# Kernel tuning notes

Hardware: AMD Instinct MI355X
Metric: run time of the kernel (lower is better)

The kernel has to match this reference:

```python
"""Two consecutive layers of a hybrid causal decoder (post-norm DeepNorm, NoPE), run for a prompt group and a sample group with shared weights.

Layer 0 (even): one combined input projection whose columns feed two parallel head groups:
  A: Conformer convolution branch: GLU -> causal depthwise conv (width 31) -> LayerNorm over channels -> swish
  B: RWKV-7 time mixing: token shift, data-dependent decay, vector-valued in-context update of a 64x64 state per head,
     per-head GroupNorm, r*k bonus term
  Each branch is multiplied by SiLU of its own gate columns; outputs are concatenated -> one output projection.
Layer 1 (odd): mixer C, dilated sliding-window attention, three head groups (window, dilation) = (128,1), (512,4), (2048,16);
  query t reads t, t-d, t-2d, ... down to t-window; group outputs merged per head slot with softmax-denominator weights;
  SiLU gate; output projection.
Every layer: x <- LayerNorm(ALPHA * x + mixer(x)).

Inputs
  x_prompt (BATCH, SEQ, D_MODEL), x_sample (DEC_BATCH, DEC_SEQ, D_MODEL)
  state_conv  (N_EVEN, DEC_BATCH, CONV_W-1, A_WIDTH)          last 30 GLU rows (depthwise conv input)
  state_shift (N_EVEN, DEC_BATCH, D_MODEL)                     last layer-input row (RWKV token shift)
  state_wkv   (N_EVEN, DEC_BATCH, B_HEADS, B_HEAD, B_HEAD)     RWKV-7 matrix state [value, key]
  cache_kv_w128 / cache_kv_w512 / cache_kv_w2048
              (N_ODD, DEC_BATCH, min(W, PAST_LEN), 2, C_HEADS, C_HEAD)   last W key/value rows per group
  followed by the weights.
Returns (y_prompt (BATCH,SEQ,D), y_sample (DEC_BATCH,DEC_SEQ,D),
  conv_p (N_EVEN,BATCH,30,A_WIDTH), conv_s (N_EVEN,DEC_BATCH,30,A_WIDTH),
  shift_p (N_EVEN,BATCH,D), shift_s (N_EVEN,DEC_BATCH,D),
  wkv_p (N_EVEN,BATCH,H,N,N), wkv_s (N_EVEN,DEC_BATCH,H,N,N),
  kv128_p (N_ODD,BATCH,min(128,SEQ),2,Hc,hd), kv128_s (N_ODD,DEC_BATCH,min(128,PAST_LEN),2,Hc,hd),
  kv512_p, kv512_s, kv2048_p, kv2048_s  likewise)
"""
import jax, jax.numpy as jnp
from jax import lax
import numpy as np

D_MODEL = 1024
BATCH = 1
SEQ = 16384
DEPTH = 2
DEC_BATCH = 32
DEC_SEQ = 4
PAST_LEN = 16384

N_EVEN = (DEPTH + 1) // 2
N_ODD = DEPTH // 2
ALPHA = (2.0 * DEPTH) ** 0.25
BETA = (8.0 * DEPTH) ** -0.25
LN_EPS = 1e-5

A_WIDTH = D_MODEL // 2
CONV_W = 31

B_WIDTH = D_MODEL // 2
B_HEAD = 64
B_HEADS = B_WIDTH // B_HEAD
DECAY_LORA = 32
A_LORA = 32
LNX_EPS = 64e-5

C_HEAD = 64
C_HEADS = D_MODEL // 128
C_GROUPS = ((128, 1), (512, 4), (2048, 16))
N_G = len(C_GROUPS)
C_GW = C_HEADS * C_HEAD

EVEN_SHIFT = 3 * B_WIDTH + DECAY_LORA + A_LORA
EVEN_COLS = EVEN_SHIFT + 3 * A_WIDTH + B_WIDTH
EVEN_SHIFT_SPLITS = [B_WIDTH, 2 * B_WIDTH, 3 * B_WIDTH, 3 * B_WIDTH + DECAY_LORA]
EVEN_REST_SPLITS = [A_WIDTH, 2 * A_WIDTH, 3 * A_WIDTH]
ODD_COLS = 3 * N_G * C_GW + C_GW
ODD_SPLITS = [N_G * C_GW, 2 * N_G * C_GW, 3 * N_G * C_GW]


def layer_norm(x, g, b, eps=LN_EPS):
    xf = x.astype(jnp.float32)
    mu = xf.mean(-1, keepdims=True)
    var = jnp.square(xf - mu).mean(-1, keepdims=True)
    return ((xf - mu) * lax.rsqrt(var + eps) * g + b).astype(x.dtype)


def wkv_step(S, inp):
    r, w, k, v, kk, a = inp
    sa = jnp.einsum('bhij,bhj->bhi', S, -kk)
    S = S * w[:, :, None, :] + sa[..., :, None] * (kk * a)[..., None, :] + v[..., :, None] * k[..., None, :]
    return S, jnp.einsum('bhij,bhj->bhi', S, r)


def even_mixer(x, conv_buf, shift_prev, wkv, w_in, conv_w, conv_b, cln_g, cln_b, mu, w0, w2, a0, a2,
               k_k, k_a, r_k, lnx_g, lnx_b, w_out):
    Bn, T, _ = x.shape
    f32 = jnp.float32
    p = x @ w_in
    p_sh, p_rest = p[..., :EVEN_SHIFT], p[..., EVEN_SHIFT:]
    p0 = shift_prev.astype(x.dtype) @ w_in[:, :EVEN_SHIFT]
    p_prev = jnp.concatenate([p0[:, None], p_sh[:, :-1]], axis=1)
    p_sh = p_sh + (p_prev - p_sh) * mu
    r, k, v, wd, ad = jnp.split(p_sh, EVEN_SHIFT_SPLITS, axis=-1)
    a_val, a_glu, a_gate, b_gate = jnp.split(p_rest, EVEN_REST_SPLITS, axis=-1)

    u = a_val * jax.nn.sigmoid(a_glu)
    u_ext = jnp.concatenate([conv_buf.astype(u.dtype), u], axis=1)
    c = lax.conv_general_dilated(u_ext, conv_w[:, None, :].astype(u.dtype), window_strides=(1,),
                                 padding='VALID', dimension_numbers=('NWC', 'WIO', 'NWC'),
                                 feature_group_count=A_WIDTH) + conv_b
    new_conv = u_ext[:, -(CONV_W - 1):]
    y_a = jax.nn.silu(layer_norm(c, cln_g, cln_b)) * jax.nn.silu(a_gate)

    heads = lambda z: z.astype(f32).reshape(Bn, T, B_HEADS, B_HEAD)
    w_log = -jax.nn.softplus(-(w0 + jnp.tanh(wd) @ w2).astype(f32)) - 0.5
    decay = jnp.exp(-jnp.exp(w_log))
    a = jax.nn.sigmoid((a0 + ad @ a2).astype(f32))
    kk = heads(k * k_k)
    kk = kk / jnp.maximum(jnp.sqrt(jnp.sum(kk * kk, -1, keepdims=True)), 1e-12)
    k_mod = k.astype(f32) * (1.0 + (a - 1.0) * k_a)
    rh, wh, kh, vh, ah = heads(r), heads(decay), heads(k_mod), heads(v), heads(a)
    xs = tuple(jnp.moveaxis(z, 1, 0) for z in (rh, wh, kh, vh, kk, ah))
    S_final, o = lax.scan(wkv_step, wkv.astype(f32), xs)
    o = jnp.moveaxis(o, 0, 1)
    om = o.mean(-1, keepdims=True)
    ov = jnp.square(o - om).mean(-1, keepdims=True)
    o = ((o - om) * lax.rsqrt(ov + LNX_EPS)).reshape(Bn, T, B_WIDTH) * lnx_g + lnx_b
    bonus = (jnp.sum(rh * kh * r_k, -1, keepdims=True) * vh).reshape(Bn, T, B_WIDTH)
    y_b = ((o + bonus) * jax.nn.silu(b_gate.astype(f32))).astype(x.dtype)

    y = jnp.concatenate([y_a, y_b], axis=-1) @ w_out
    return y, new_conv, x[:, -1], S_final


def band_dilated_attention(q, k, v, window, dil):
    Bn, T, H, hd = q.shape
    span = window // dil
    L = T // dil
    nb = -(-L // span)
    Lp = nb * span

    def classes(z):
        z = z.reshape(Bn, L, dil, H, hd).transpose(0, 2, 1, 3, 4).reshape(Bn * dil, L, H, hd)
        z = jnp.pad(z, ((0, 0), (0, Lp - L), (0, 0), (0, 0)))
        return z.reshape(Bn * dil, nb, span, H, hd)

    def band(z):
        prev = jnp.pad(z[:, :-1], ((0, 0), (1, 0), (0, 0), (0, 0), (0, 0)))
        return jnp.concatenate([prev, z], axis=2)

    qb = classes(q)
    kb, vb = band(classes(k)), band(classes(v))
    s = jnp.einsum('nbqhd,nbkhd->nbhqk', qb, kb).astype(jnp.float32) * (hd ** -0.5)
    qi = np.arange(span)[:, None]
    ki = np.arange(2 * span)[None, :]
    in_band = (ki >= qi) & (ki <= qi + span)
    mask = np.where(np.arange(nb)[:, None, None] == 0, in_band & (ki >= span), in_band)
    s = jnp.where(mask[None, :, None], s, -jnp.inf)
    lse = jax.nn.logsumexp(s, axis=-1)
    pr = jnp.exp(s - lse[..., None])
    o = jnp.einsum('nbhqk,nbkhd->nbqhd', pr, vb.astype(jnp.float32))
    o = o.reshape(Bn, dil, Lp, H, hd)[:, :, :L].transpose(0, 2, 1, 3, 4).reshape(Bn, T, H, hd)
    lse = lse.transpose(0, 1, 3, 2).reshape(Bn, dil, Lp, H)[:, :, :L].transpose(0, 2, 1, 3).reshape(Bn, T, H)
    return o, lse


def gathered_dilated_attention(q, kv_ext, window, dil, n_buf):
    S, hd = q.shape[1], q.shape[-1]
    span = window // dil
    idx = n_buf + np.arange(S)[:, None] - dil * np.arange(span + 1)[None, :]
    valid = idx >= 0
    g = kv_ext[:, np.maximum(idx, 0)]
    s = jnp.einsum('bshd,bsjhd->bshj', q, g[:, :, :, 0]).astype(jnp.float32) * (hd ** -0.5)
    s = jnp.where(valid[None, :, None, :], s, -jnp.inf)
    lse = jax.nn.logsumexp(s, axis=-1)
    pr = jnp.exp(s - lse[..., None])
    o = jnp.einsum('bshj,bsjhd->bshd', pr, g[:, :, :, 1].astype(jnp.float32))
    return o, lse


def odd_mixer(x, bufs, w_in, w_out):
    Bn, T, _ = x.shape
    p = x @ w_in
    q, k, v, gate = jnp.split(p, ODD_SPLITS, axis=-1)
    q = q.reshape(Bn, T, N_G, C_HEADS, C_HEAD)
    k = k.reshape(Bn, T, N_G, C_HEADS, C_HEAD)
    v = v.reshape(Bn, T, N_G, C_HEADS, C_HEAD)
    outs, lses, new = [], [], []
    for gi, (win, dil) in enumerate(C_GROUPS):
        kv = jnp.stack([k[:, :, gi], v[:, :, gi]], axis=2)
        if bufs is None:
            o, lse = band_dilated_attention(q[:, :, gi], k[:, :, gi], v[:, :, gi], win, dil)
            new.append(kv[:, -min(win, T):])
        else:
            buf = bufs[gi].astype(kv.dtype)
            n_buf = buf.shape[1]
            ext = jnp.concatenate([buf, kv], axis=1)
            o, lse = gathered_dilated_attention(q[:, :, gi], ext, win, dil, n_buf)
            new.append(ext[:, -n_buf:])
        outs.append(o)
        lses.append(lse)
    wts = jax.nn.softmax(jnp.stack(lses, 0), axis=0)
    o = jnp.einsum('gbth,gbthd->bthd', wts, jnp.stack(outs, 0))
    y = (o.reshape(Bn, T, C_GW) * jax.nn.silu(gate.astype(jnp.float32))).astype(x.dtype) @ w_out
    return y, new


def setup_inputs(seed: int = 0) -> dict:
    key = jax.random.key(seed)
    ks = iter(jax.random.split(key, 40))
    nrm = lambda shape, scale=1.0: scale * jax.random.normal(next(ks), shape, jnp.float32)
    lb = [min(w, PAST_LEN) for w, _ in C_GROUPS]
    return {
        'x_prompt': nrm((BATCH, SEQ, D_MODEL)),
        'x_sample': nrm((DEC_BATCH, DEC_SEQ, D_MODEL)),
        'state_conv': nrm((N_EVEN, DEC_BATCH, CONV_W - 1, A_WIDTH), 0.5),
        'state_shift': nrm((N_EVEN, DEC_BATCH, D_MODEL)),
        'state_wkv': nrm((N_EVEN, DEC_BATCH, B_HEADS, B_HEAD, B_HEAD), 0.3),
        'cache_kv_w128': nrm((N_ODD, DEC_BATCH, lb[0], 2, C_HEADS, C_HEAD)),
        'cache_kv_w512': nrm((N_ODD, DEC_BATCH, lb[1], 2, C_HEADS, C_HEAD)),
        'cache_kv_w2048': nrm((N_ODD, DEC_BATCH, lb[2], 2, C_HEADS, C_HEAD)),
        'w_in_even': nrm((N_EVEN, D_MODEL, EVEN_COLS), D_MODEL ** -0.5),
        'conv_w': nrm((N_EVEN, CONV_W, A_WIDTH), CONV_W ** -0.5),
        'conv_b': nrm((N_EVEN, A_WIDTH), 0.02),
        'conv_ln_g': 1.0 + nrm((N_EVEN, A_WIDTH), 0.05),
        'conv_ln_b': nrm((N_EVEN, A_WIDTH), 0.02),
        'mu_shift': jax.random.uniform(next(ks), (N_EVEN, EVEN_SHIFT), jnp.float32),
        'w0': jnp.linspace(-6.0, -1.0, B_WIDTH, dtype=jnp.float32) + nrm((N_EVEN, B_WIDTH), 0.1),
        'w2': nrm((N_EVEN, DECAY_LORA, B_WIDTH), 0.1 * DECAY_LORA ** -0.5),
        'a0': nrm((N_EVEN, B_WIDTH), 0.1),
        'a2': nrm((N_EVEN, A_LORA, B_WIDTH), 0.5 * A_LORA ** -0.5),
        'k_k': 0.85 + nrm((N_EVEN, B_WIDTH), 0.05),
        'k_a': 1.0 + nrm((N_EVEN, B_WIDTH), 0.05),
        'r_k': nrm((N_EVEN, B_HEADS, B_HEAD), 0.1),
        'lnx_g': 1.0 + nrm((N_EVEN, B_WIDTH), 0.05),
        'lnx_b': nrm((N_EVEN, B_WIDTH), 0.02),
        'w_out_even': nrm((N_EVEN, A_WIDTH + B_WIDTH, D_MODEL), BETA * (A_WIDTH + B_WIDTH) ** -0.5),
        'w_in_odd': nrm((N_ODD, D_MODEL, ODD_COLS), D_MODEL ** -0.5),
        'w_out_odd': nrm((N_ODD, C_GW, D_MODEL), BETA * C_GW ** -0.5),
        'ln_g': 1.0 + nrm((DEPTH, D_MODEL), 0.05),
        'ln_b': nrm((DEPTH, D_MODEL), 0.02),
    }


def reference(x_prompt, x_sample, state_conv, state_shift, state_wkv, cache_kv_w128, cache_kv_w512,
              cache_kv_w2048, w_in_even, conv_w, conv_b, conv_ln_g, conv_ln_b, mu_shift, w0, w2, a0, a2,
              k_k, k_a, r_k, lnx_g, lnx_b, w_out_even, w_in_odd, w_out_odd, ln_g, ln_b):
    xp, xs = x_prompt, x_sample
    nbp = xp.shape[0]
    caches = (cache_kv_w128, cache_kv_w512, cache_kv_w2048)
    conv_p, conv_s, shift_p, shift_s, wkv_p, wkv_s = [], [], [], [], [], []
    kv_p = [[] for _ in C_GROUPS]
    kv_s = [[] for _ in C_GROUPS]
    for l in range(DEPTH):
        i = l // 2
        if l % 2 == 0:
            ev = (w_in_even[i], conv_w[i], conv_b[i], conv_ln_g[i], conv_ln_b[i], mu_shift[i], w0[i], w2[i],
                  a0[i], a2[i], k_k[i], k_a[i], r_k[i], lnx_g[i], lnx_b[i], w_out_even[i])
            yp, cp, sp, wp = even_mixer(xp, jnp.zeros((nbp, CONV_W - 1, A_WIDTH), xp.dtype),
                                        jnp.zeros((nbp, D_MODEL), xp.dtype),
                                        jnp.zeros((nbp, B_HEADS, B_HEAD, B_HEAD), jnp.float32), *ev)
            ys, cs, ss, ws = even_mixer(xs, state_conv[i], state_shift[i], state_wkv[i], *ev)
            conv_p.append(cp); conv_s.append(cs)
            shift_p.append(sp); shift_s.append(ss)
            wkv_p.append(wp); wkv_s.append(ws)
        else:
            yp, newp = odd_mixer(xp, None, w_in_odd[i], w_out_odd[i])
            ys, news = odd_mixer(xs, tuple(c[i] for c in caches), w_in_odd[i], w_out_odd[i])
            for gi in range(N_G):
                kv_p[gi].append(newp[gi]); kv_s[gi].append(news[gi])
        xp = layer_norm(ALPHA * xp + yp, ln_g[l], ln_b[l])
        xs = layer_norm(ALPHA * xs + ys, ln_g[l], ln_b[l])
    return (xp, xs,
            jnp.stack(conv_p), jnp.stack(conv_s),
            jnp.stack(shift_p), jnp.stack(shift_s),
            jnp.stack(wkv_p), jnp.stack(wkv_s),
            jnp.stack(kv_p[0]), jnp.stack(kv_s[0]),
            jnp.stack(kv_p[1]), jnp.stack(kv_s[1]),
            jnp.stack(kv_p[2]), jnp.stack(kv_s[2]))
```

## Files before the change

### kernel.hip

```cpp
#include <hip/hip_runtime.h>
#include <hip/hip_bf16.h>
#include <hip/hip_cooperative_groups.h>
#include <cstdio>
namespace cg = cooperative_groups;

#ifndef MEGA
#define MEGA 1
#endif
#ifndef REPMASK
#define REPMASK 0
#endif

typedef __attribute__((ext_vector_type(8))) short bf16x8;
typedef __attribute__((ext_vector_type(4))) float f32x4;
typedef unsigned short u16;
#define DEVI __device__ __forceinline__

constexpr int T = 16384;
constexpr int NS = 128;
constexpr int MT = T + NS;
constexpr int MX = MT + 32;
constexpr int MP = 16640;
constexpr int EC = 3648, ECP = 3712, OC = 5120;
constexpr float ALPHA = 1.41421356237f;
constexpr int SCAN_STRIDE = MT * 512;
constexpr int SMEM_BYTES = 61440;

struct Params {
  const float *x_prompt, *x_sample, *state_conv, *state_shift, *state_wkv, *cache0, *cache1, *cache2;
  const float *w_in_even, *conv_w, *conv_b, *cln_g, *cln_b, *mu, *w0, *w2, *a0, *a2, *k_k, *k_a, *r_k,
      *lnx_g, *lnx_b, *w_out_even, *w_in_odd, *w_out_odd, *ln_g, *ln_b;
  float *y_prompt, *y_sample, *conv_p, *conv_s, *shift_p, *shift_s, *wkv_p, *wkv_s, *kvp0, *kvs0, *kvp1, *kvs1,
      *kvp2, *kvs2;
  u16 *Xb, *WinE, *WoutE, *WinO, *WoutO, *Y, *X1b, *O2;
  float *Z, *X1, *P, *scan, *U, *Oraw, *AO, *LSE, *Gbuf, *Hbuf, *Sst;
  u16* QKVG;
  unsigned* bar;
};

DEVI u16 f2bf(float f) {
  unsigned u = __float_as_uint(f);
  u += 0x7fffu + ((u >> 16) & 1u);
  return (u16)(u >> 16);
}
template <int CTRL> DEVI float dppf(float x) {
  return __builtin_bit_cast(float, __builtin_amdgcn_mov_dpp(__builtin_bit_cast(int, x), CTRL, 0xf, 0xf, true));
}
DEVI float row16_sum(float x) {
  x += dppf<0x128>(x);
  x += dppf<0x124>(x);
  x += dppf<0x4E>(x);
  x += dppf<0xB1>(x);
  return x;
}
DEVI float row16_max(float x) {
  x = fmaxf(x, dppf<0x128>(x));
  x = fmaxf(x, dppf<0x124>(x));
  x = fmaxf(x, dppf<0x4E>(x));
  x = fmaxf(x, dppf<0xB1>(x));
  return x;
}
DEVI float wave_sum(float v) {
  v = row16_sum(v);
  v += __shfl_xor(v, 16);
  v += __shfl_xor(v, 32);
  return v;
}
DEVI float wave_max(float v) {
  v = row16_max(v);
  v = fmaxf(v, __shfl_xor(v, 16));
  v = fmaxf(v, __shfl_xor(v, 32));
  return v;
}
DEVI float frcp(float x) { return __builtin_amdgcn_rcpf(x); }
DEVI float sigmoidf_(float x) { return frcp(1.f + __expf(-x)); }
DEVI float siluf_(float x) { return x * frcp(1.f + __expf(-x)); }
DEVI int prev_row(int row) {
  if (row < T) return row - 1;
  int q = row - T;
  if (q & 3) return row - 1;
  return MT + (q >> 2);
}

__device__ void transpose_tile(const float* __restrict__ W, u16* __restrict__ Wt, int K, int N, int tk, int tn,
                               float* lds) {
  const int tid = threadIdx.x;
  const int k0 = tk * 64, n0 = tn * 64;
  __syncthreads();
  for (int e = tid; e < 4096; e += 256) {
    int kk = e >> 6, nn = e & 63;
    int n = n0 + nn;
    lds[kk * 65 + nn] = (n < N) ? W[(long)(k0 + kk) * N + n] : 0.f;
  }
  __syncthreads();
  for (int e = tid; e < 4096; e += 256) {
    int nn = e >> 6, kk = e & 63;
    Wt[(long)(n0 + nn) * K + k0 + kk] = f2bf(lds[kk * 65 + nn]);
  }
}

template <int W>
__device__ void copy_cache(const float* __restrict__ src, float* __restrict__ dst, int bid, int nb) {
  constexpr int per_b = (W - 4) * 256;
  constexpr int total = 32 * per_b;
  const float4* s4 = (const float4*)src;
  float4* d4 = (float4*)dst;
  const int stride = nb * 256;
  for (int i = bid * 256 + threadIdx.x; i < total; i += 4 * stride) {
    float4 v[4];
    int o[4];
#pragma unroll
    for (int k = 0; k < 4; ++k) {
      const int idx = i + k * stride;
      const int ii = min(idx, total - 1);
      const int b = ii / per_b, rem = ii - b * per_b;
      o[k] = idx < total ? b * (W * 256) + rem : -1;
      v[k] = s4[b * (W * 256) + rem + 1024];
    }
#pragma unroll
    for (int k = 0; k < 4; ++k)
      if (o[k] >= 0) d4[o[k]] = v[k];
  }
}

__device__ void phaseA(const Params& p, int bid, int nb, char* smem) {
  const int tid = threadIdx.x;
  {
    const long total = (long)MP * 256;
    for (long i = (long)bid * 256 + tid; i < total; i += (long)nb * 256) {
      int row = (int)(i >> 8), c4 = (int)(i & 255);
      float4 v = make_float4(0.f, 0.f, 0.f, 0.f);
      if (row < T) v = ((const float4*)p.x_prompt)[(long)row * 256 + c4];
      else if (row < MT) v = ((const float4*)p.x_sample)[(long)(row - T) * 256 + c4];
      else if (row < MX) v = ((const float4*)p.state_shift)[(long)(row - MT) * 256 + c4];
      ushort4 o;
      o.x = f2bf(v.x); o.y = f2bf(v.y); o.z = f2bf(v.z); o.w = f2bf(v.w);
      ((ushort4*)p.Xb)[i] = o;
    }
  }
  {
    const int n0 = 16 * 58, n1 = n0 + 16 * 16, n2 = n1 + 16 * 80, n3 = n2 + 8 * 16;
    for (int t = bid; t < n3; t += nb) {
      if (t < n0) transpose_tile(p.w_in_even, p.WinE, 1024, EC, t % 16, t / 16, (float*)smem);
      else if (t < n1) transpose_tile(p.w_out_even, p.WoutE, 1024, 1024, (t - n0) % 16, (t - n0) / 16, (float*)smem);
      else if (t < n2) transpose_tile(p.w_in_odd, p.WinO, 1024, OC, (t - n1) % 16, (t - n1) / 16, (float*)smem);
      else transpose_tile(p.w_out_odd, p.WoutO, 512, 1024, (t - n2) % 8, (t - n2) / 8, (float*)smem);
    }
  }
  for (int i = bid * 256 + tid; i < 30 * 512; i += nb * 256) p.U[i - 30 * 512] = 0.f;
  for (int i = bid * 256 + tid; i < 1024 + 32 * 1024; i += nb * 256) {
    if (i < 1024) p.shift_p[i] = p.x_prompt[(long)(T - 1) * 1024 + i];
    else {
      int q = i - 1024, b = q >> 10, c = q & 1023;
      p.shift_s[q] = p.x_sample[(long)(b * 4 + 3) * 1024 + c];
    }
  }
}

template <int EPI>
__device__ void gemm_phase(const u16* __restrict__ A, const u16* __restrict__ Bt, int K, int nM, int nN,
                           float* __restrict__ C, int ldc, const float* __restrict__ res0,
                           const float* __restrict__ res1, int bid, int nb, char* smem) {
  u16* sA = (u16*)smem;
  u16* sB = sA + 2 * 5120;
  const int tid = threadIdx.x, lane = tid & 63, w = tid >> 6, wm = w >> 1, wn = w & 1;
  const int lr = lane & 15, lq = lane >> 4;
  const int ntiles = nM * nN, nk = K / 32;
  const int r0 = tid >> 2, kc = tid & 3;
  const int so0 = r0 * 40 + kc * 8, so1 = so0 + 64 * 40;
  for (int tile = bid; tile < ntiles; tile += nb) {
    int nig = 8 * nN, gid = tile / nig, fm = gid * 8, gsz = min(nM - fm, 8);
    int tm = fm + ((tile % nig) % gsz), tn = (tile % nig) / gsz;
    const u16* a0p = A + (long)(tm * 128 + r0) * K + kc * 8;
    const u16* a1p = a0p + 64L * K;
    const u16* b0p = Bt + (long)(tn * 128 + r0) * K + kc * 8;
    const u16* b1p = b0p + 64L * K;
    uint4 ea0 = *(const uint4*)a0p, ea1 = *(const uint4*)a1p, eb0 = *(const uint4*)b0p, eb1 = *(const uint4*)b1p;
    uint4 oa0 = *(const uint4*)(a0p + 32), oa1 = *(const uint4*)(a1p + 32), ob0 = *(const uint4*)(b0p + 32),
          ob1 = *(const uint4*)(b1p + 32);
    f32x4 acc[4][4];
#pragma unroll
    for (int mi = 0; mi < 4; ++mi)
#pragma unroll
      for (int ni = 0; ni < 4; ++ni) acc[mi][ni] = (f32x4){0.f, 0.f, 0.f, 0.f};
    __syncthreads();
    *(uint4*)&sA[so0] = ea0; *(uint4*)&sA[so1] = ea1; *(uint4*)&sB[so0] = eb0; *(uint4*)&sB[so1] = eb1;
    __syncthreads();
    auto compute = [&](int buf) {
      const u16* cA = sA + buf * 5120;
      const u16* cB = sB + buf * 5120;
      bf16x8 af[4], bfr[4];
#pragma unroll
      for (int mi = 0; mi < 4; ++mi) af[mi] = *(const bf16x8*)&cA[(wm * 64 + mi * 16 + lr) * 40 + lq * 8];
#pragma unroll
      for (int ni = 0; ni < 4; ++ni) bfr[ni] = *(const bf16x8*)&cB[(wn * 64 + ni * 16 + lr) * 40 + lq * 8];
#pragma unroll
      for (int mi = 0; mi < 4; ++mi)
#pragma unroll
        for (int ni = 0; ni < 4; ++ni)
          acc[mi][ni] = __builtin_amdgcn_mfma_f32_16x16x32_bf16(af[mi], bfr[ni], acc[mi][ni], 0, 0, 0);
    };
    for (int kt = 0; kt < nk; kt += 2) {
      {
        const int kn = min(kt + 2, nk - 1) * 32;
        ea0 = *(const uint4*)(a0p + kn); ea1 = *(const uint4*)(a1p + kn);
        eb0 = *(const uint4*)(b0p + kn); eb1 = *(const uint4*)(b1p + kn);
      }
      __builtin_amdgcn_sched_barrier(0);
      compute(0);
      __builtin_amdgcn_sched_barrier(0);
      *(uint4*)&sA[5120 + so0] = oa0; *(uint4*)&sA[5120 + so1] = oa1;
      *(uint4*)&sB[5120 + so0] = ob0; *(uint4*)&sB[5120 + so1] = ob1;
      __syncthreads();
      {
        const int kn = min(kt + 3, nk - 1) * 32;
        oa0 = *(const uint4*)(a0p + kn); oa1 = *(const uint4*)(a1p + kn);
        ob0 = *(const uint4*)(b0p + kn); ob1 = *(const uint4*)(b1p + kn);
      }
      __builtin_amdgcn_sched_barrier(0);
      compute(1);
      __builtin_amdgcn_sched_barrier(0);
      *(uint4*)&sA[so0] = ea0; *(uint4*)&sA[so1] = ea1; *(uint4*)&sB[so0] = eb0; *(uint4*)&sB[so1] = eb1;
      __syncthreads();
    }
#pragma unroll
    for (int mi = 0; mi < 4; ++mi) {
#pragma unroll
      for (int j = 0; j < 4; ++j) {
        const int row = tm * 128 + wm * 64 + mi * 16 + lq * 4 + j;
        const int col = tn * 128 + wn * 64 + lr;
        float* cp = C + (long)row * ldc + col;
        if (EPI == 2) {
          u16* cb = (u16*)C + (long)row * ldc + col;
          const float sc = (tn * 128 < 1536) ? 0.125f : 1.f;
#pragma unroll
          for (int ni = 0; ni < 4; ++ni) cb[ni * 16] = f2bf(acc[mi][ni][j] * sc);
        } else if (EPI == 1) {
          const float* rp = (row < T ? res0 + (long)row * 1024 : res1 + (long)(row - T) * 1024) + col;
#pragma unroll
          for (int ni = 0; ni < 4; ++ni) cp[ni * 16] = acc[mi][ni][j] + ALPHA * rp[ni * 16];
        } else {
#pragma unroll
          for (int ni = 0; ni < 4; ++ni) cp[ni * 16] = acc[mi][ni][j];
        }
      }
      asm volatile("" ::: "memory");
    }
  }
}

template <int EPI>
__device__ void gemm_big(const u16* __restrict__ A, const u16* __restrict__ Bt, int K, int nM, int nN,
                         float* __restrict__ C, int ldc, int bid, int nb, char* smem) {
  u16* sA = (u16*)smem;
  u16* sB = sA + 2 * 10240;
  const int tid = threadIdx.x, lane = tid & 63, w = tid >> 6, wm = w >> 1, wn = w & 1;
  const int lr = lane & 15, lq = lane >> 4;
  const int ntiles = nM * nN, nk = K / 32;
  const int r0 = tid >> 2, kc = tid & 3;
  const int so = r0 * 40 + kc * 8;
  for (int tile = bid; tile < ntiles; tile += nb) {
    int nig = 8 * nN, gid = tile / nig, fm = gid * 8, gsz = min(nM - fm, 8);
    int tm = fm + ((tile % nig) % gsz), tn = (tile % nig) / gsz;
    const u16* ap = A + (long)(tm * 256 + r0) * K + kc * 8;
    const u16* bp = Bt + (long)(tn * 128 + r0) * K + kc * 8;
    uint4 ra0 = *(const uint4*)ap, ra1 = *(const uint4*)(ap + 64L * K), ra2 = *(const uint4*)(ap + 128L * K),
          ra3 = *(const uint4*)(ap + 192L * K);
    uint4 rb0 = *(const uint4*)bp, rb1 = *(const uint4*)(bp + 64L * K);
    f32x4 acc[8][4];
#pragma unroll
    for (int mi = 0; mi < 8; ++mi)
#pragma unroll
      for (int ni = 0; ni < 4; ++ni) acc[mi][ni] = (f32x4){0.f, 0.f, 0.f, 0.f};
    __syncthreads();
    *(uint4*)&sA[so] = ra0; *(uint4*)&sA[so + 2560] = ra1; *(uint4*)&sA[so + 5120] = ra2; *(uint4*)&sA[so + 7680] = ra3;
    *(uint4*)&sB[so] = rb0; *(uint4*)&sB[so + 2560] = rb1;
    __syncthreads();
    for (int kt = 0; kt < nk; ++kt) {
      const int buf = kt & 1;
      {
        const int kn = min(kt + 1, nk - 1) * 32;
        ra0 = *(const uint4*)(ap + kn); ra1 = *(const uint4*)(ap + 64L * K + kn);
        ra2 = *(const uint4*)(ap + 128L * K + kn); ra3 = *(const uint4*)(ap + 192L * K + kn);
        rb0 = *(const uint4*)(bp + kn); rb1 = *(const uint4*)(bp + 64L * K + kn);
      }
      __builtin_amdgcn_sched_barrier(0);
      const u16* cA = sA + buf * 10240;
      const u16* cB = sB + buf * 5120;
      bf16x8 bfr[4];
#pragma unroll
      for (int ni = 0; ni < 4; ++ni) bfr[ni] = *(const bf16x8*)&cB[(wn * 64 + ni * 16 + lr) * 40 + lq * 8];
#pragma unroll
      for (int mi = 0; mi < 8; ++mi) {
        const bf16x8 af = *(const bf16x8*)&cA[(wm * 128 + mi * 16 + lr) * 40 + lq * 8];
#pragma unroll
        for (int ni = 0; ni < 4; ++ni)
          acc[mi][ni] = __builtin_amdgcn_mfma_f32_16x16x32_bf16(af, bfr[ni], acc[mi][ni], 0, 0, 0);
      }
      __builtin_amdgcn_sched_barrier(0);
      {
        u16* nA = sA + (buf ^ 1) * 10240;
        u16* nB = sB + (buf ^ 1) * 5120;
        *(uint4*)&nA[so] = ra0; *(uint4*)&nA[so + 2560] = ra1; *(uint4*)&nA[so + 5120] = ra2; *(uint4*)&nA[so + 7680] = ra3;
        *(uint4*)&nB[so] = rb0; *(uint4*)&nB[so + 2560] = rb1;
      }
      __syncthreads();
    }
#pragma unroll
    for (int mi = 0; mi < 8; ++mi) {
#pragma unroll
      for (int j = 0; j < 4; ++j) {
        const int row = tm * 256 + wm * 128 + mi * 16 + lq * 4 + j;
        const int col = tn * 128 + wn * 64 + lr;
        if (EPI == 2) {
          u16* cb = (u16*)C + (long)row * ldc + col;
          const float sc = (tn * 128 < 1536) ? 0.125f : 1.f;
#pragma unroll
          for (int ni = 0; ni < 4; ++ni) cb[ni * 16] = f2bf(acc[mi][ni][j] * sc);
        } else {
          float* cp = C + (long)row * ldc + col;
#pragma unroll
          for (int ni = 0; ni < 4; ++ni) cp[ni * 16] = acc[mi][ni][j];
        }
      }
      asm volatile("" ::: "memory");
    }
  }
}

__device__ void phaseC(const Params& p, int bid, int nb, char* smem) {
  float* lwd = (float*)smem;
  float* lad = lwd + 256;
  const int tid = threadIdx.x;
  const float* __restrict__ P = p.P;
#pragma unroll 1
  for (int half = 0; half < 2; ++half) {
    const int c = tid + half * 256;
    float w2c[32], a2c[32];
#pragma unroll
    for (int l = 0; l < 32; ++l) { w2c[l] = p.w2[l * 512 + c]; a2c[l] = p.a2[l * 512 + c]; }
    const float w0c = p.w0[c], a0c = p.a0[c];
    const float mur = p.mu[c], muk = p.mu[512 + c], muv = p.mu[1024 + c];
    const float kkc = p.k_k[c], kac = p.k_a[c];
    const float mwa = p.mu[1536 + (tid & 63)];
    for (int it = bid; it < MT / 8; it += nb) {
      const int row0 = it * 8;
      __syncthreads();
#pragma unroll
      for (int e = tid; e < 512; e += 256) {
        int r = e >> 6, cc = e & 63;
        int row = row0 + r, prow = prev_row(row);
        float cur = P[(long)row * ECP + 1536 + cc];
        float prv = prow >= 0 ? P[(long)prow * ECP + 1536 + cc] : 0.f;
        float val = cur + (prv - cur) * mwa;
        if (cc < 32) lwd[r * 32 + cc] = 1.f - 2.f * frcp(1.f + __expf(2.f * val));
        else lad[r * 32 + cc - 32] = val;
      }
      __syncthreads();
#pragma unroll 2
      for (int r = 0; r < 8; ++r) {
        const int row = row0 + r, prow = prev_row(row);
        const float* pc = P + (long)row * ECP;
        const float cr = pc[c], ck = pc[512 + c], cv = pc[1024 + c], cval = pc[1600 + c], cglu = pc[2112 + c];
        float pr = 0.f, pk = 0.f, pv = 0.f;
        if (prow >= 0) { const float* pp = P + (long)prow * ECP; pr = pp[c]; pk = pp[512 + c]; pv = pp[1024 + c]; }
        float aw = w0c, aa = a0c;
#pragma unroll
        for (int l4 = 0; l4 < 8; ++l4) {
          const float4 x = *(const float4*)&lwd[r * 32 + l4 * 4];
          const float4 y = *(const float4*)&lad[r * 32 + l4 * 4];
          aw += x.x * w2c[l4 * 4] + x.y * w2c[l4 * 4 + 1] + x.z * w2c[l4 * 4 + 2] + x.w * w2c[l4 * 4 + 3];
          aa += y.x * a2c[l4 * 4] + y.y * a2c[l4 * 4 + 1] + y.z * a2c[l4 * 4 + 2] + y.w * a2c[l4 * 4 + 3];
        }
        float rr = cr + (pr - cr) * mur, kx = ck + (pk - ck) * muk, vv = cv + (pv - cv) * muv;
        float z = -aw;
        float sp = fmaxf(z, 0.f) + __logf(1.f + __expf(-fabsf(z)));
        float decay = __expf(-__expf(-sp - 0.5f));
        float a = sigmoidf_(aa);
        float kkv = kx * kkc;
        float ss = wave_sum(kkv * kkv);
        kkv = kkv * fminf(__builtin_amdgcn_rsqf(ss), 1e12f);
        float kmod = kx * (1.f + (a - 1.f) * kac);
        float* so = p.scan + (long)row * 3072 + c;
        so[0] = rr;
        so[512] = decay;
        so[1024] = kmod;
        so[1536] = vv;
        so[2048] = kkv;
        so[2560] = -(kkv * a);
        p.U[(long)row * 512 + c] = cval * sigmoidf_(cglu);
      }
    }
  }
}

typedef float f2 __attribute__((ext_vector_type(2)));
constexpr int CH = 128;
constexpr int NCH = T / CH;
DEVI float row8_sum(float x) {
  x += dppf<0x141>(x);
  x += dppf<0x4E>(x);
  x += dppf<0xB1>(x);
  return x;
}
template <int R, bool P1>
__device__ void scan_chunk(const Params& p, int h, int row0, int nsteps, const float* __restrict__ init,
                           float* __restrict__ fin0, float* __restrict__ fin1, char* smem) {
  constexpr bool OUT = !P1;
  float* buf = (float*)smem;
  const int tid = threadIdx.x, lane = tid & 63, w = tid >> 6, cg = lane & 7, rg = lane >> 3;
  const int rowb = w * 8 * R + rg * R, j0 = cg * 8;
  const bool isG = P1 && (rowb >= 64);
  const int ib = rowb & 63;
  f2 S[R][4];
#pragma unroll
  for (int rr = 0; rr < R; ++rr) {
    if (!P1) {
      float4 t0 = *(const float4*)(init + (ib + rr) * 64 + j0), t1 = *(const float4*)(init + (ib + rr) * 64 + j0 + 4);
      S[rr][0] = (f2){t0.x, t0.y}; S[rr][1] = (f2){t0.z, t0.w};
      S[rr][2] = (f2){t1.x, t1.y}; S[rr][3] = (f2){t1.z, t1.w};
    } else {
      int d = isG ? ib + rr - j0 : -1;
#pragma unroll
      for (int q = 0; q < 4; ++q) S[rr][q] = (f2){d == 2 * q ? 1.f : 0.f, d == 2 * q + 1 ? 1.f : 0.f};
    }
  }
  const int nch = (nsteps + 15) >> 4;
  const float* __restrict__ sc = p.scan;
  float4 pre[6];
  __syncthreads();
#pragma unroll
  for (int q = 0; q < 6; ++q) {
    int e = tid + q * 256, st = e / 96, rem = e - st * 96, a = rem >> 4, f4 = rem & 15;
    pre[q] = make_float4(0.f, 0.f, 0.f, 0.f);
    if (st < nsteps) pre[q] = *(const float4*)(sc + (long)(row0 + st) * 3072 + a * 512 + h * 64 + f4 * 4);
  }
#pragma unroll
  for (int q = 0; q < 6; ++q) *(float4*)(buf + (tid + q * 256) * 4) = pre[q];
  __syncthreads();
  for (int c = 0; c < nch; ++c) {
    const int s0 = c * 16;
    const int n = min(16, nsteps - s0);
    if (c + 1 < nch) {
#pragma unroll
      for (int q = 0; q < 6; ++q) {
        int e = tid + q * 256, st = e / 96, rem = e - st * 96, a = rem >> 4, f4 = rem & 15;
        int gs = s0 + 16 + st;
        pre[q] = make_float4(0.f, 0.f, 0.f, 0.f);
        if (gs < nsteps) pre[q] = *(const float4*)(sc + (long)(row0 + gs) * 3072 + a * 512 + h * 64 + f4 * 4);
      }
    }
    const float* cb = buf + (c & 1) * 6144;
    for (int s = 0; s < n; ++s) {
      const float* L = cb + s * 384;
      f2 wv[4], kv[4], kkv[4], nbv[4], rv[4];
      {
        const float4 a = *(const float4*)(L + 64 + j0), b = *(const float4*)(L + 64 + j0 + 4);
        wv[0] = (f2){a.x, a.y}; wv[1] = (f2){a.z, a.w}; wv[2] = (f2){b.x, b.y}; wv[3] = (f2){b.z, b.w};
      }
      {
        const float4 a = *(const float4*)(L + 128 + j0), b = *(const float4*)(L + 128 + j0 + 4);
        kv[0] = (f2){a.x, a.y}; kv[1] = (f2){a.z, a.w}; kv[2] = (f2){b.x, b.y}; kv[3] = (f2){b.z, b.w};
      }
      {
        const float4 a = *(const float4*)(L + 256 + j0), b = *(const float4*)(L + 256 + j0 + 4);
        kkv[0] = (f2){a.x, a.y}; kkv[1] = (f2){a.z, a.w}; kkv[2] = (f2){b.x, b.y}; kkv[3] = (f2){b.z, b.w};
      }
      {
        const float4 a = *(const float4*)(L + 320 + j0), b = *(const float4*)(L + 320 + j0 + 4);
        nbv[0] = (f2){a.x, a.y}; nbv[1] = (f2){a.z, a.w}; nbv[2] = (f2){b.x, b.y}; nbv[3] = (f2){b.z, b.w};
      }
      if (OUT) {
        const float4 a = *(const float4*)(L + j0), b = *(const float4*)(L + j0 + 4);
        rv[0] = (f2){a.x, a.y}; rv[1] = (f2){a.z, a.w}; rv[2] = (f2){b.x, b.y}; rv[3] = (f2){b.z, b.w};
      }
      float vi[R];
      if (R == 4) {
        const float4 t = *(const float4*)(L + 192 + ib);
        vi[0] = t.x; vi[1] = t.y; vi[2] = t.z; vi[R - 1] = t.w;
      } else {
        const float2 t = *(const float2*)(L + 192 + ib);
        vi[0] = t.x; vi[1] = t.y;
      }
      float o[R];
#pragma unroll
      for (int rr = 0; rr < R; ++rr) {
        f2 t = S[rr][0] * kkv[0] + S[rr][1] * kkv[1] + S[rr][2] * kkv[2] + S[rr][3] * kkv[3];
        const float sum = row8_sum(t.x + t.y);
        if (isG) {
#pragma unroll
          for (int q = 0; q < 4; ++q) S[rr][q] = S[rr][q] * wv[q] + nbv[q] * sum;
        } else {
#pragma unroll
          for (int q = 0; q < 4; ++q) S[rr][q] = S[rr][q] * wv[q] + (kv[q] * vi[rr] + nbv[q] * sum);
        }
        if (OUT) {
          f2 t2 = S[rr][0] * rv[0] + S[rr][1] * rv[1] + S[rr][2] * rv[2] + S[rr][3] * rv[3];
          o[rr] = row8_sum(t2.x + t2.y);
        }
      }
      if (OUT && cg == 0) {
        float* op = buf + 12288 + s * 64 + ib;
        if (R == 4) *(float4*)op = make_float4(o[0], o[1], o[2], o[R - 1]);
        else *(float2*)op = make_float2(o[0], o[1]);
      }
    }
    if (OUT) {
      __syncthreads();
      const int tk = tid >> 4, ch = (tid & 15) * 4;
      if (tk < n) {
        const float4 o4 = *(const float4*)(buf + 12288 + tk * 64 + ch);
        const float mean = row16_sum(o4.x + o4.y + o4.z + o4.w) * (1.f / 64.f);
        const float d0 = o4.x - mean, d1 = o4.y - mean, d2 = o4.z - mean, d3 = o4.w - mean;
        const float rstd = rsqrtf(row16_sum(d0 * d0 + d1 * d1 + d2 * d2 + d3 * d3) * (1.f / 64.f) + 64e-5f);
        const float* L = cb + tk * 384;
        const float4 r4 = *(const float4*)(L + ch), k4 = *(const float4*)(L + 128 + ch), v4 = *(const float4*)(L + 192 + ch);
        const float4 rk4 = *(const float4*)(p.r_k + h * 64 + ch);
        const float4 lg = *(const float4*)(p.lnx_g + h * 64 + ch), lb = *(const float4*)(p.lnx_b + h * 64 + ch);
        const float bsum = row16_sum(r4.x * k4.x * rk4.x + r4.y * k4.y * rk4.y + r4.z * k4.z * rk4.z + r4.w * k4.w * rk4.w);
        const long row = row0 + s0 + tk;
        const float4 gt = *(const float4*)(p.P + row * ECP + 3136 + h * 64 + ch);
        ushort4 ob;
        ob.x = f2bf((d0 * rstd * lg.x + lb.x + bsum * v4.x) * siluf_(gt.x));
        ob.y = f2bf((d1 * rstd * lg.y + lb.y + bsum * v4.y) * siluf_(gt.y));
        ob.z = f2bf((d2 * rstd * lg.z + lb.z + bsum * v4.z) * siluf_(gt.z));
        ob.w = f2bf((d3 * rstd * lg.w + lb.w + bsum * v4.w) * siluf_(gt.w));
        *(ushort4*)(p.Y + row * 1024 + 512 + h * 64 + ch) = ob;
      }
    }
    if (c + 1 < nch) {
      float* nbuf = buf + ((c + 1) & 1) * 6144;
#pragma unroll
      for (int q = 0; q < 6; ++q) *(float4*)(nbuf + (tid + q * 256) * 4) = pre[q];
    }
    __syncthreads();
  }
  float* fin = isG ? fin1 : fin0;
  if (fin) {
#pragma unroll
    for (int rr = 0; rr < R; ++rr) {
      *(float4*)(fin + (ib + rr) * 64 + j0) = make_float4(S[rr][0].x, S[rr][0].y, S[rr][1].x, S[rr][1].y);
      *(float4*)(fin + (ib + rr) * 64 + j0 + 4) = make_float4(S[rr][2].x, S[rr][2].y, S[rr][3].x, S[rr][3].y);
    }
  }
}

#define P2_LOAD(G, HV, cc) { const int c_ = min((cc), NCH - 1); \
    _Pragma("unroll") for (int u = 0; u < 16; ++u) G[u] = Gh[(long)c_ * 4096 + (q * 16 + u) * 64 + j]; \
    HV = *(const float2*)(Hh + (long)c_ * 4096 + (i0 + oi) * 64 + oj); }
#define P2_STEP(G, HV, cc) { \
    *(float2*)(Sh + (long)(cc) * 4096 + (i0 + oi) * 64 + oj) = make_float2(s0, s1); \
    sS[oj * 8 + oi] = s0; sS[(oj + 1) * 8 + oi] = s1; \
    __syncthreads(); \
    float acc[8]; \
    _Pragma("unroll") for (int i = 0; i < 8; ++i) acc[i] = 0.f; \
    _Pragma("unroll") for (int u = 0; u < 16; ++u) { \
      const int jp = q * 16 + u; \
      const float4 sa = *(const float4*)(sS + jp * 8), sb = *(const float4*)(sS + jp * 8 + 4); \
      acc[0] += sa.x * G[u]; acc[1] += sa.y * G[u]; acc[2] += sa.z * G[u]; acc[3] += sa.w * G[u]; \
      acc[4] += sb.x * G[u]; acc[5] += sb.y * G[u]; acc[6] += sb.z * G[u]; acc[7] += sb.w * G[u]; } \
    _Pragma("unroll") for (int i = 0; i < 8; ++i) red[(q * 8 + i) * 64 + j] = acc[i]; \
    __syncthreads(); \
    s0 = HV.x; s1 = HV.y; \
    _Pragma("unroll") for (int qq = 0; qq < 4; ++qq) { \
      const float2 rv = *(const float2*)(red + (qq * 8 + oi) * 64 + oj); s0 += rv.x; s1 += rv.y; } }
__device__ void scan_pass2(const Params& p, int item, char* smem) {
  float* sS = (float*)smem;
  float* red = sS + 512;
  const int tid = threadIdx.x, q = tid >> 6, j = tid & 63;
  const int h = item >> 3, i0 = (item & 7) * 8;
  const int oi = tid >> 5, oj = (tid & 31) * 2;
  float s0 = 0.f, s1 = 0.f;
  const float* Gh = p.Gbuf + (long)h * NCH * 4096;
  const float* Hh = p.Hbuf + (long)h * NCH * 4096;
  float* Sh = p.Sst + (long)h * NCH * 4096;
  float g0[16], g1[16], g2[16], g3[16];
  float2 h0, h1, h2, h3;
  P2_LOAD(g0, h0, 0) P2_LOAD(g1, h1, 1) P2_LOAD(g2, h2, 2)
  __syncthreads();
  for (int c = 0; c < NCH; c += 4) {
    P2_LOAD(g3, h3, c + 3) P2_STEP(g0, h0, c)
    P2_LOAD(g0, h0, c + 4) P2_STEP(g1, h1, c + 1)
    P2_LOAD(g1, h1, c + 5) P2_STEP(g2, h2, c + 2)
    P2_LOAD(g2, h2, c + 6) P2_STEP(g3, h3, c + 3)
  }
  *(float2*)(p.wkv_p + h * 4096 + (i0 + oi) * 64 + oj) = make_float2(s0, s1);
}

DEVI void conv4(const Params& p, int row0, int ch, float& a0, float& a1, float& a2, float& a3) {
  const bool prm = row0 < T;
  const int b = (row0 - T) >> 2;
  const float* pb = p.U + (long)(row0 - 30) * 512 + ch;
  const float* pa = prm ? pb : p.state_conv + (long)(b * 30) * 512 + ch;
  float u[34];
  const float cb = p.conv_b[ch];
  a0 = cb; a1 = cb; a2 = cb; a3 = cb;
#pragma unroll
  for (int e = 0; e < 19; ++e) u[e] = pa[e * 512];
#pragma unroll
  for (int j = 0; j < 16; ++j) {
    const float wv = p.conv_w[j * 512 + ch];
    a0 += wv * u[j]; a1 += wv * u[j + 1]; a2 += wv * u[j + 2]; a3 += wv * u[j + 3];
  }
  asm volatile("" ::: "memory");
#pragma unroll
  for (int e = 19; e < 34; ++e) u[e] = (e < 30 ? pa : pb)[e * 512];
#pragma unroll
  for (int j = 16; j < 31; ++j) {
    const float wv = p.conv_w[j * 512 + ch];
    a0 += wv * u[j]; a1 += wv * u[j + 1]; a2 += wv * u[j + 2]; a3 += wv * u[j + 3];
  }
}
__device__ void conv_item(const Params& p, int grp, char* smem) {
  float* red = (float*)smem;
  const int tid = threadIdx.x, lane = tid & 63, w = tid >> 6;
  const int row0 = grp * 4;
  float acc[2][4];
  conv4(p, row0, tid, acc[0][0], acc[0][1], acc[0][2], acc[0][3]);
  asm volatile("" ::: "memory");
  conv4(p, row0, tid + 256, acc[1][0], acc[1][1], acc[1][2], acc[1][3]);
  float s[4];
#pragma unroll
  for (int r = 0; r < 4; ++r) s[r] = wave_sum(acc[0][r] + acc[1][r]);
  __syncthreads();
  if (lane == 0) { red[w * 4 + 0] = s[0]; red[w * 4 + 1] = s[1]; red[w * 4 + 2] = s[2]; red[w * 4 + 3] = s[3]; }
  __syncthreads();
  float mean[4];
#pragma unroll
  for (int r = 0; r < 4; ++r) mean[r] = (red[r] + red[4 + r] + red[8 + r] + red[12 + r]) * (1.f / 512.f);
#pragma unroll
  for (int r = 0; r < 4; ++r) {
    float d0 = acc[0][r] - mean[r], d1 = acc[1][r] - mean[r];
    s[r] = wave_sum(d0 * d0 + d1 * d1);
  }
  __syncthreads();
  if (lane == 0) { red[w * 4 + 0] = s[0]; red[w * 4 + 1] = s[1]; red[w * 4 + 2] = s[2]; red[w * 4 + 3] = s[3]; }
  __syncthreads();
#pragma unroll
  for (int hh = 0; hh < 2; ++hh) {
    const int ch = tid + hh * 256;
    const float lg = p.cln_g[ch], lb = p.cln_b[ch];
#pragma unroll
    for (int r = 0; r < 4; ++r) {
      float var = (red[r] + red[4 + r] + red[8 + r] + red[12 + r]) * (1.f / 512.f);
      float rstd = rsqrtf(var + 1e-5f);
      float y = (acc[hh][r] - mean[r]) * rstd * lg + lb;
      float gate = p.P[(long)(row0 + r) * ECP + 2624 + ch];
      p.Y[(long)(row0 + r) * 1024 + ch] = f2bf(siluf_(y) * siluf_(gate));
    }
  }
}

__device__ void phaseD1(const Params& p, int bid, int nb, char* smem) {
  for (int it = bid; it < 8 * NCH; it += nb) {
    const int h = it / NCH, c = it - h * NCH;
    scan_chunk<4, true>(p, h, c * CH, CH, nullptr, p.Hbuf + (long)it * 4096, p.Gbuf + (long)it * 4096, smem);
  }
  for (int it = bid; it < 256; it += nb) {
    const int b = it >> 3, h = it & 7;
    scan_chunk<2, false>(p, h, T + b * 4, 4, p.state_wkv + (long)it * 4096, p.wkv_s + (long)it * 4096, nullptr, smem);
  }
  for (int g = bid; g < MT / 4; g += nb) conv_item(p, g, smem);
}
__device__ void phaseD2(const Params& p, int bid, int nb, char* smem) {
  if (bid < 64) { scan_pass2(p, bid, smem); return; }
  copy_cache<128>(p.cache0, p.kvs0, bid - 64, nb - 64);
  copy_cache<512>(p.cache1, p.kvs1, bid - 64, nb - 64);
  copy_cache<2048>(p.cache2, p.kvs2, bid - 64, nb - 64);
}
__device__ void phaseD3(const Params& p, int bid, int nb, char* smem) {
  for (int it = bid; it < 8 * NCH; it += nb) {
    const int h = it / NCH, c = it - h * NCH;
    scan_chunk<2, false>(p, h, c * CH, CH, p.Sst + (long)it * 4096, nullptr, nullptr, smem);
  }
}

__device__ void conv_state_out(const Params& p, int bid, int nb) {
  for (int i = bid * 256 + threadIdx.x; i < 15360 + 491520; i += nb * 256) {
    if (i < 15360) p.conv_p[i] = p.U[(long)(T - 30) * 512 + i];
    else {
      int q = i - 15360, b = q / 15360, rem = q - b * 15360, r = rem >> 9, ch = rem & 511;
      p.conv_s[q] = r < 26 ? p.state_conv[(long)(b * 30 + r + 4) * 512 + ch] : p.U[(long)(T + b * 4 + r - 26) * 512 + ch];
    }
  }
}

__device__ void ln_phase(const float* __restrict__ Z, const float* res0, const float* res1,
                         const float* __restrict__ g, const float* __restrict__ bta,
                         float* out0, float* out1, u16* outb, int bid, int nb) {
  const int lane = threadIdx.x & 63, w = threadIdx.x >> 6;
  for (int row = bid * 4 + w; row < MT; row += nb * 4) {
    const float4* z4 = (const float4*)(Z + (long)row * 1024);
    float4 v[4];
    float s = 0.f;
    const float4* r4 =(const float4*)(row < T ? res0 + (long)row * 1024 : res1 + (long)(row - T) * 1024);
#pragma unroll
    for (int i = 0; i < 4; ++i) {
      float4 z = z4[lane + i * 64], r = r4[lane + i * 64];
      v[i].x = z.x + ALPHA * r.x; v[i].y = z.y + ALPHA * r.y; v[i].z = z.z + ALPHA * r.z; v[i].w = z.w + ALPHA * r.w;
      s += v[i].x + v[i].y + v[i].z + v[i].w;
    }
    float mean = wave_sum(s) * (1.f / 1024.f);
    float q = 0.f;
#pragma unroll
    for (int i = 0; i < 4; ++i) {
      float a = v[i].x - mean, b = v[i].y - mean, c = v[i].z - mean, d = v[i].w - mean;
      q += a * a + b * b + c * c + d * d;
    }
    float rstd = rsqrtf(wave_sum(q) * (1.f / 1024.f) + 1e-5f);
    float* op = row < T ? out0 + (long)row * 1024 : out1 + (long)(row - T) * 1024;
#pragma unroll
    for (int i = 0; i < 4; ++i) {
      float4 gg = ((const float4*)g)[lane + i * 64], bb = ((const float4*)bta)[lane + i * 64];
      float4 o;
      o.x = (v[i].x - mean) * rstd * gg.x + bb.x;
      o.y = (v[i].y - mean) * rstd * gg.y + bb.y;
      o.z = (v[i].z - mean) * rstd * gg.z + bb.z;
      o.w = (v[i].w - mean) * rstd * gg.w + bb.w;
      ((float4*)op)[lane + i * 64] = o;
      if (outb) {
        ushort4 ob;
        ob.x = f2bf(o.x); ob.y = f2bf(o.y); ob.z = f2bf(o.z); ob.w = f2bf(o.w);
        ((ushort4*)(outb + (long)row * 1024))[lane + i * 64] = ob;
      }
    }
  }
}

DEVI float bf2f(u16 v) { return __uint_as_float((unsigned)v << 16); }
struct AttnItem { int g, dil, h, c, l0, qoff; };
DEVI AttnItem attn_decode(int item) {
  AttnItem a;
  a.g = item >> 11;
  const int rem = item & 2047;
  a.dil = a.g == 0 ? 1 : (a.g == 1 ? 4 : 16);
  const int nlb = (T / a.dil) >> 6;
  a.h = rem & 7;
  const int cl = rem >> 3;
  a.c = cl / nlb;
  a.l0 = (cl - a.c * nlb) * 64;
  a.qoff = a.g * 512 + a.h * 64;
  return a;
}
DEVI void attn_load_qk(const Params& p, const AttnItem& a, uint4& rq0, uint4& rq1, uint4 (&rk)[6]) {
  const int tid = threadIdx.x;
  const u16* __restrict__ Q = p.QKVG;
  {
    const int row = tid >> 3, cc = tid & 7;
    rq0 = *(const uint4*)(Q + ((long)(a.l0 + row) * a.dil + a.c) * OC + a.qoff + cc * 8);
    rq1 = *(const uint4*)(Q + ((long)(a.l0 + row + 32) * a.dil + a.c) * OC + a.qoff + cc * 8);
  }
#pragma unroll
  for (int i = 0; i < 6; ++i) {
    const int ch = tid + i * 256, row = ch >> 3, cc = ch & 7;
    const int lp = a.l0 - 128 + row;
    rk[i] = make_uint4(0u, 0u, 0u, 0u);
    if (lp >= 0) rk[i] = *(const uint4*)(Q + ((long)lp * a.dil + a.c) * OC + 1536 + a.qoff + cc * 8);
  }
}
DEVI void attn_load_v(const Params& p, const AttnItem& a, uint4 (&rv)[8]) {
  const int tid = threadIdx.x;
  const u16* __restrict__ Q = p.QKVG;
#pragma unroll
  for (int i = 0; i < 2; ++i) {
    const int task = tid + i * 256, kq = task >> 3, dq = task & 7;
#pragma unroll
    for (int u = 0; u < 4; ++u) {
      const int ki = kq * 4 + u, lp = a.l0 - 128 + ki;
      rv[i * 4 + u] = make_uint4(0u, 0u, 0u, 0u);
      if (task < 416 && ki < 192 && lp >= 0)
        rv[i * 4 + u] = *(const uint4*)(Q + ((long)lp * a.dil + a.c) * OC + 3072 + a.qoff + dq * 8);
    }
  }
}
DEVI unsigned pk_lo(unsigned a, unsigned b) { return (a & 0xffffu) | (b << 16); }
DEVI unsigned pk_hi(unsigned a, unsigned b) { return (a >> 16) | (b & 0xffff0000u); }
DEVI void attn_store_v(u16* sVt, const uint4 (&rv)[8]) {
  const int tid = threadIdx.x;
#pragma unroll
  for (int i = 0; i < 2; ++i) {
    const int task = tid + i * 256, kq = task >> 3, dq = task & 7;
    if (task < 416) {
      const uint4 v0 = rv[i * 4], v1 = rv[i * 4 + 1], v2 = rv[i * 4 + 2], v3 = rv[i * 4 + 3];
      u16* base = sVt + (dq * 8) * 208 + kq * 4;
      *(uint2*)(base + 0 * 208) = make_uint2(pk_lo(v0.x, v1.x), pk_lo(v2.x, v3.x));
      *(uint2*)(base + 1 * 208) = make_uint2(pk_hi(v0.x, v1.x), pk_hi(v2.x, v3.x));
      *(uint2*)(base + 2 * 208) = make_uint2(pk_lo(v0.y, v1.y), pk_lo(v2.y, v3.y));
      *(uint2*)(base + 3 * 208) = make_uint2(pk_hi(v0.y, v1.y), pk_hi(v2.y, v3.y));
      *(uint2*)(base + 4 * 208) = make_uint2(pk_lo(v0.z, v1.z), pk_lo(v2.z, v3.z));
      *(uint2*)(base + 5 * 208) = make_uint2(pk_hi(v0.z, v1.z), pk_hi(v2.z, v3.z));
      *(uint2*)(base + 6 * 208) = make_uint2(pk_lo(v0.w, v1.w), pk_lo(v2.w, v3.w));
      *(uint2*)(base + 7 * 208) = make_uint2(pk_hi(v0.w, v1.w), pk_hi(v2.w, v3.w));
    }
  }
}

__device__ void attn_prompt_phase(const Params& p, int bid, int nb, char* smem) {
  u16* sQ = (u16*)smem;
  u16* sK = sQ + 64 * 72;
  u16* sVt = sK;
  u16* sP = sK + 192 * 72;
  const int tid = threadIdx.x, lane = tid & 63, w = tid >> 6, lr = lane & 15, lq = lane >> 4;
  uint4 rq0, rq1, rk[6], rv[8];
  { AttnItem a = attn_decode(min(bid, 6143)); attn_load_qk(p, a, rq0, rq1, rk); }
  for (int item = bid; item < 6144; item += nb) {
    const AttnItem a = attn_decode(item);
    __syncthreads();
    *(uint4*)&sQ[(tid >> 3) * 72 + (tid & 7) * 8] = rq0;
    *(uint4*)&sQ[((tid >> 3) + 32) * 72 + (tid & 7) * 8] = rq1;
#pragma unroll
    for (int i = 0; i < 6; ++i) { const int ch = tid + i * 256; *(uint4*)&sK[(ch >> 3) * 72 + (ch & 7) * 8] = rk[i]; }
    __syncthreads();
    attn_load_v(p, a, rv);
    bf16x8 qf[2];
    qf[0] = *(const bf16x8*)&sQ[(w * 16 + lr) * 72 + lq * 8];
    qf[1] = *(const bf16x8*)&sQ[(w * 16 + lr) * 72 + 32 + lq * 8];
    f32x4 s[9];
#pragma unroll
    for (int kt = 0; kt < 9; ++kt) {
      s[kt] = (f32x4){0.f, 0.f, 0.f, 0.f};
#pragma unroll
      for (int ks = 0; ks < 2; ++ks) {
        bf16x8 kf = *(const bf16x8*)&sK[((w + kt) * 16 + lr) * 72 + ks * 32 + lq * 8];
        s[kt] = __builtin_amdgcn_mfma_f32_16x16x32_bf16(qf[ks], kf, s[kt], 0, 0, 0);
      }
    }
    float m[4], sum[4];
#pragma unroll
    for (int j = 0; j < 4; ++j) {
      float mx = -1e30f;
#pragma unroll
      for (int kt = 0; kt < 9; ++kt) {
        int delta = lq * 4 + j + 128 - kt * 16 - lr;
        int lp = a.l0 - 128 + (w + kt) * 16 + lr;
        bool valid = (delta >= 0) && (delta <= 128) && (lp >= 0);
        float v = valid ? s[kt][j] : -1e30f;
        s[kt][j] = v;
        mx = fmaxf(mx, v);
      }
      mx = row16_max(mx);
      float sm = 0.f;
#pragma unroll
      for (int kt = 0; kt < 9; ++kt) {
        float pe = s[kt][j] > -1e29f ? __expf(s[kt][j] - mx) : 0.f;
        s[kt][j] = pe;
        sm += pe;
      }
      m[j] = mx;
      sum[j] = row16_sum(sm);
    }
    u16* wp = sP + w * 16 * 168;
#pragma unroll
    for (int j = 0; j < 4; ++j) {
#pragma unroll
      for (int kt = 0; kt < 9; ++kt) wp[(lq * 4 + j) * 168 + kt * 16 + lr] = f2bf(s[kt][j]);
      wp[(lq * 4 + j) * 168 + 144 + lr] = 0;
    }
    __syncthreads();
    attn_store_v(sVt, rv);
    { AttnItem an = attn_decode(min(item + nb, 6143)); attn_load_qk(p, an, rq0, rq1, rk); }
    __syncthreads();
    f32x4 o[4];
#pragma unroll
    for (int nt = 0; nt < 4; ++nt) o[nt] = (f32x4){0.f, 0.f, 0.f, 0.f};
#pragma unroll
    for (int ks = 0; ks < 5; ++ks) {
      bf16x8 pf = *(const bf16x8*)&wp[lr * 168 + ks * 32 + lq * 8];
#pragma unroll
      for (int nt = 0; nt < 4; ++nt) {
        bf16x8 vf = *(const bf16x8*)&sVt[(nt * 16 + lr) * 208 + w * 16 + ks * 32 + lq * 8];
        o[nt] = __builtin_amdgcn_mfma_f32_16x16x32_bf16(pf, vf, o[nt], 0, 0, 0);
      }
    }
#pragma unroll
    for (int j = 0; j < 4; ++j) {
      long t = (long)(a.l0 + w * 16 + lq * 4 + j) * a.dil + a.c;
      float inv = 1.f / sum[j];
#pragma unroll
      for (int nt = 0; nt < 4; ++nt) p.AO[((long)a.g * MT + t) * 512 + a.h * 64 + nt * 16 + lr] = o[nt][j] * inv;
      if (lr == 0) p.LSE[((long)a.g * MT + t) * 8 + a.h] = m[j] + __logf(sum[j]);
    }
  }
}

__device__ void attn_sample_item(const Params& p, int witem, float* sp) {
  const int lane = threadIdx.x & 63;
  const int h = witem & 7, g = (witem >> 3) % 3, bs = witem / 24, b = bs >> 2, s = bs & 3;
  const int dil = g == 0 ? 1 : (g == 1 ? 4 : 16);
  const int W = g == 0 ? 128 : (g == 1 ? 512 : 2048);
  const float* cache = g == 0 ? p.cache0 : (g == 1 ? p.cache1 : p.cache2);
  const int row = T + b * 4 + s;
  const u16* q = p.QKVG + (long)row * OC + g * 512 + h * 64;
  float sc[3];
#pragma unroll
  for (int u = 0; u < 3; ++u) {
    int j = lane + u * 64;
    sc[u] = -1e30f;
    if (j <= 128) {
      int idx = W + s - dil * j;
      float d = 0.f;
      if (idx >= W) {
        const u16* kp = p.QKVG + (long)(T + b * 4 + idx - W) * OC + 1536 + g * 512 + h * 64;
#pragma unroll 4
        for (int f = 0; f < 64; ++f) d += bf2f(kp[f]) * bf2f(q[f]);
      } else {
        const float* kp = cache + ((long)(b * W + idx) * 2) * 512 + h * 64;
#pragma unroll 4
        for (int f = 0; f < 16; ++f) {
          float4 kv = *(const float4*)(kp + f * 4);
          ushort4 qv = *(const ushort4*)(q + f * 4);
          d += kv.x * bf2f(qv.x) + kv.y * bf2f(qv.y) + kv.z * bf2f(qv.z) + kv.w * bf2f(qv.w);
        }
      }
      sc[u] = d;
    }
  }
  float mx = wave_max(fmaxf(fmaxf(sc[0], sc[1]), sc[2]));
  float sm = 0.f;
#pragma unroll
  for (int u = 0; u < 3; ++u) {
    int j = lane + u * 64;
    float pe = j <= 128 ? __expf(sc[u] - mx) : 0.f;
    sm += pe;
    if (j <= 128) sp[j] = pe;
  }
  sm = wave_sum(sm);
  __builtin_amdgcn_s_waitcnt(0);
  __builtin_amdgcn_wave_barrier();
  float o = 0.f;
  for (int j = 0; j <= 128; ++j) {
    int idx = W + s - dil * j;
    float vv;
    if (idx >= W) vv = bf2f(p.QKVG[(long)(T + b * 4 + idx - W) * OC + 3072 + g * 512 + h * 64 + lane]);
    else vv = cache[((long)(b * W + idx) * 2 + 1) * 512 + h * 64 + lane];
    o += sp[j] * vv;
  }
  p.AO[((long)g * MT + row) * 512 + h * 64 + lane] = o / sm;
  if (lane == 0) p.LSE[((long)g * MT + row) * 8 + h] = mx + __logf(sm);
  __builtin_amdgcn_wave_barrier();
}

__device__ void phaseI(const Params& p, int bid, int nb, char* smem) {
  attn_prompt_phase(p, bid, nb, smem);
  __syncthreads();
  float* sp = (float*)smem + (threadIdx.x >> 6) * 160;
  for (int it = bid * 4 + (threadIdx.x >> 6); it < 3072; it += nb * 4) attn_sample_item(p, it, sp);
}

DEVI float4 bf4_to_f4(uint2 v) {
  return make_float4(__uint_as_float(v.x << 16), __uint_as_float(v.x & 0xffff0000u), __uint_as_float(v.y << 16),
                     __uint_as_float(v.y & 0xffff0000u));
}
__device__ void copy_kv_out(const Params& p, int g, int W, float* kvp, float* kvs, int bid, int nb) {
  const u16* Q = p.QKVG;
  const int np = W * 256;
  const int ns = 32 * 4 * 256;
  for (int i = bid * 256 + threadIdx.x; i < np + ns; i += nb * 256) {
    if (i < np) {
      int r = i >> 8, rem = i & 255, kv = rem >> 7, c4 = rem & 127;
      ((float4*)kvp)[i] = bf4_to_f4(*(const uint2*)(Q + (long)(T - W + r) * OC + 1536 + kv * 1536 + g * 512 + c4 * 4));
    } else {
      int q = i - np, bs = q >> 8, rem = q & 255, kv = rem >> 7, c4 = rem & 127, b = bs >> 2, s = bs & 3;
      ((float4*)kvs)[((long)(b * W + W - 4 + s) * 2 + kv) * 128 + c4] =
          bf4_to_f4(*(const uint2*)(Q + (long)(T + bs) * OC + 1536 + kv * 1536 + g * 512 + c4 * 4));
    }
  }
}

__device__ void phaseI2(const Params& p, int bid, int nb) {
  const int tid = threadIdx.x;
  for (int i = bid * 256 + tid; i < MT * 128; i += nb * 256) {
    int row = i >> 7, c4 = i & 127, h = c4 >> 4;
    float l0 = p.LSE[((long)row) * 8 + h], l1 = p.LSE[((long)MT + row) * 8 + h], l2 = p.LSE[((long)2 * MT + row) * 8 + h];
    float mx = fmaxf(l0, fmaxf(l1, l2));
    float e0 = __expf(l0 - mx), e1 = __expf(l1 - mx), e2 = __expf(l2 - mx);
    float inv = 1.f / (e0 + e1 + e2);
    e0 *= inv; e1 *= inv; e2 *= inv;
    float4 a0 = ((const float4*)p.AO)[(long)row * 128 + c4];
    float4 a1 = ((const float4*)p.AO)[((long)MT + row) * 128 + c4];
    float4 a2 = ((const float4*)p.AO)[((long)2 * MT + row) * 128 + c4];
    float4 gt = bf4_to_f4(*(const uint2*)(p.QKVG + (long)row * OC + 4608 + c4 * 4));
    ushort4 ob;
    ob.x = f2bf((e0 * a0.x + e1 * a1.x + e2 * a2.x) * siluf_(gt.x));
    ob.y = f2bf((e0 * a0.y + e1 * a1.y + e2 * a2.y) * siluf_(gt.y));
    ob.z = f2bf((e0 * a0.z + e1 * a1.z + e2 * a2.z) * siluf_(gt.z));
    ob.w = f2bf((e0 * a0.w + e1 * a1.w + e2 * a2.w) * siluf_(gt.w));
    ((ushort4*)p.O2)[(long)row * 128 + c4] = ob;
  }
  copy_kv_out(p, 0, 128, p.kvp0, p.kvs0, bid, nb);
  copy_kv_out(p, 1, 512, p.kvp1, p.kvs1, bid, nb);
  copy_kv_out(p, 2, 2048, p.kvp2, p.kvs2, bid, nb);
}

#define XB_TMO      128
#define XB_XCNT(j)  (256  + 64 * (j))
#define XB_XSUB(j)  (1280 + 64 * (j))
#define XB_XGEN(j)  (2304 + 64 * (j))
#define XB_TOP      3328
#define XB_TOPGEN   3392
#define XCD_BAR_WORDS 3456
#define XB_SPIN_CAP (1u << 18)
#define LAS __attribute__((address_space(3)))

__device__ __forceinline__ unsigned xb_ld(unsigned* p)              { return __hip_atomic_load(p, __ATOMIC_RELAXED, __HIP_MEMORY_SCOPE_AGENT); }
__device__ __forceinline__ unsigned xb_add(unsigned* p, unsigned v) { return __hip_atomic_fetch_add(p, v, __ATOMIC_RELAXED, __HIP_MEMORY_SCOPE_AGENT); }
__device__ __forceinline__ unsigned xb_xcc_id() { return (unsigned)__builtin_amdgcn_s_getreg((3 << 11) | 20) & 0xFu; }
#define XB_SPIN(cond, bar) do { unsigned _sp = 0; while (cond) { __builtin_amdgcn_s_sleep(1); \
    if ((++_sp & 255u) == 0u) { if (xb_ld(&(bar)[XB_TMO])) break; if (_sp > XB_SPIN_CAP) { atomicAdd(&(bar)[XB_TMO], 1u); break; } } } } while (0)

struct XcdBarrier {
    unsigned* bar; unsigned x;
    volatile LAS unsigned* st;
};

__device__ __forceinline__ XcdBarrier xcd_barrier_post(unsigned* bar, volatile LAS unsigned* st) {
    XcdBarrier b; b.bar = bar; b.x = xb_xcc_id(); b.st = st;
    if (threadIdx.x == 0) (void)xb_add(&bar[XB_XCNT(b.x)], 1u);
    return b;
}
__device__ __forceinline__ void xcd_barrier_complete(unsigned* bar, unsigned x, unsigned& nloc, unsigned& nx) {
    const unsigned G = gridDim.x * gridDim.y * gridDim.z;
    unsigned sum, cnt, mine, sp = 0u;
    for (;;) {
        sum = 0u; cnt = 0u; mine = 0u;
#pragma unroll
        for (unsigned j = 0; j < 16; ++j) { const unsigned c = xb_ld(&bar[XB_XCNT(j)]); sum += c; cnt += (c > 0u) ? 1u : 0u; mine = (j == x) ? c : mine; }
        if (sum == G) break;
        __builtin_amdgcn_s_sleep(1);
        if ((++sp & 255u) == 0u) { if (xb_ld(&bar[XB_TMO])) break; if (sp > XB_SPIN_CAP) { atomicAdd(&bar[XB_TMO], 1u); break; } }
    }
    nloc = mine > 0u ? mine : 1u; nx = cnt > 0u ? cnt : 1u;
}

__device__ __forceinline__ void xcd_barrier(const XcdBarrier& b) {
    asm volatile("s_waitcnt vmcnt(0)" ::: "memory");
    __syncthreads();
    if (threadIdx.x == 0) {
        unsigned* bar = b.bar;
        __builtin_amdgcn_s_waitcnt(0);
        unsigned nloc = b.st[0], nx = b.st[1];
        if (nloc == 0u) { xcd_barrier_complete(bar, b.x, nloc, nx); b.st[0] = nloc; b.st[1] = nx; }
        const unsigned old = xb_add(&bar[XB_XSUB(b.x)], 1u);
        const unsigned gen = old / nloc;
        if (old + 1u == (gen + 1u) * nloc) {
            __builtin_amdgcn_fence(__ATOMIC_RELEASE, "agent");
            asm volatile("s_waitcnt vmcnt(0)" ::: "memory");
            const unsigned og = xb_add(&bar[XB_TOP], 1u);
            const unsigned tg = og / nx;
            if (og + 1u == (tg + 1u) * nx) xb_add(&bar[XB_TOPGEN], 1u);
            else XB_SPIN(xb_ld(&bar[XB_TOPGEN]) == tg, bar);
            __builtin_amdgcn_fence(__ATOMIC_ACQUIRE, "agent");
            xb_add(&bar[XB_XGEN(b.x)], 1u);
            asm volatile("s_waitcnt vmcnt(0)" ::: "memory");
        } else {
            XB_SPIN(xb_ld(&bar[XB_XGEN(b.x)]) == gen, bar);
            __builtin_amdgcn_fence(__ATOMIC_ACQUIRE, "agent");
            asm volatile("s_waitcnt vmcnt(0)" ::: "memory");
        }
    }
    __syncthreads();
}


template <int PH> DEVI void run_phase(const Params& p, int bid, int nb, char* smem) {
  if (PH == 0) phaseA(p, bid, nb, smem);
  if (PH == 1) gemm_big<0>(p.Xb, p.WinE, 1024, 65, 29, p.P, ECP, bid, nb, smem);
  if (PH == 2) phaseC(p, bid, nb, smem);
  if (PH == 3) phaseD1(p, bid, nb, smem);
  if (PH == 4) phaseD2(p, bid, nb, smem);
  if (PH == 5) { phaseD3(p, bid, nb, smem); conv_state_out(p, bid, nb); }
  if (PH == 6) gemm_phase<0>(p.Y, p.WoutE, 1024, 129, 8, p.Z, 1024, nullptr, nullptr, bid, nb, smem);
  if (PH == 7) ln_phase(p.Z, p.x_prompt, p.x_sample, p.ln_g, p.ln_b, p.X1, p.X1 + (long)T * 1024, p.X1b, bid, nb);
  if (PH == 8) gemm_big<2>(p.X1b, p.WinO, 1024, 65, 40, (float*)p.QKVG, OC, bid, nb, smem);
  if (PH == 9) phaseI(p, bid, nb, smem);
  if (PH == 10) phaseI2(p, bid, nb);
  if (PH == 11) gemm_phase<0>(p.O2, p.WoutO, 512, 129, 8, p.Z, 1024, nullptr, nullptr, bid, nb, smem);
  if (PH == 12) ln_phase(p.Z, p.X1, p.X1 + (long)T * 1024, p.ln_g + 1024, p.ln_b + 1024, p.y_prompt, p.y_sample, nullptr, bid, nb);
}
constexpr int NPH = 13;
template <int PH> DEVI void run_all(const Params& p, int bid, int nb, char* smem, const XcdBarrier& xb) {
  run_phase<PH>(p, bid, nb, smem);
  if constexpr (((REPMASK) >> PH) & 1) { xcd_barrier(xb); run_phase<PH>(p, bid, nb, smem); }
  if constexpr (PH + 1 < NPH) { xcd_barrier(xb); run_all<PH + 1>(p, bid, nb, smem, xb); }
}

#if MEGA
__global__ void __launch_bounds__(256, 2) mega_kernel(Params p) {
  __shared__ __attribute__((aligned(16))) char smem[SMEM_BYTES];
  __shared__ uint4 xb_words;
  const int bid = blockIdx.x, nb = gridDim.x;
  if (threadIdx.x == 0) xb_words = make_uint4(0u, 0u, 0u, 0u);
  __syncthreads();
  XcdBarrier xb = xcd_barrier_post(p.bar, (volatile LAS unsigned*)&xb_words);
  if (p.bar == nullptr) cg::this_grid().sync();
#ifdef XSYNC
  for (int i = 0; i < XSYNC; ++i) xcd_barrier(xb);
#endif
  run_all<0>(p, bid, nb, smem, xb);
}
#else
template <int PH> __global__ void __launch_bounds__(256, 2) phase_kernel(Params p) {
  __shared__ __attribute__((aligned(16))) char smem[SMEM_BYTES];
  run_phase<PH>(p, blockIdx.x, gridDim.x, smem);
}
#endif

extern "C" void kernel_launch(void* const* d_in, const int* in_sizes, int n_in, void* d_out, int out_size,
                              void* d_ws, size_t ws_size, hipStream_t stream) {
  Params p{};
  const float** ins = (const float**)&p.x_prompt;
  for (int i = 0; i < 28; ++i) ins[i] = (const float*)d_in[i];
  float* o = (float*)d_out;
  p.y_prompt = o; o += 16777216;
  p.y_sample = o; o += 131072;
  p.conv_p = o; o += 15360;
  p.conv_s = o; o += 491520;
  p.shift_p = o; o += 1024;
  p.shift_s = o; o += 32768;
  p.wkv_p = o; o += 32768;
  p.wkv_s = o; o += 1048576;
  p.kvp0 = o; o += 131072;
  p.kvs0 = o; o += 4194304;
  p.kvp1 = o; o += 524288;
  p.kvs1 = o; o += 16777216;
  p.kvp2 = o; o += 2097152;
  p.kvs2 = o; o += 67108864;
  char* w = (char*)d_ws;
  size_t off = 0;
  auto take = [&](size_t bytes) { char* r = w + off; off += (bytes + 255) & ~(size_t)255; return r; };
  p.Xb = (u16*)take((size_t)MP * 1024 * 2);
  p.WinE = (u16*)take((size_t)ECP * 1024 * 2);
  p.WoutE = (u16*)take((size_t)1024 * 1024 * 2);
  p.WinO = (u16*)take((size_t)OC * 1024 * 2);
  p.WoutO = (u16*)take((size_t)1024 * 512 * 2);
  p.Y = (u16*)take((size_t)MP * 1024 * 2);
  p.X1b = (u16*)take((size_t)MP * 1024 * 2);
  p.O2 = (u16*)take((size_t)MP * 512 * 2);
  p.Z = (float*)take((size_t)MP * 1024 * 4);
  p.X1 = (float*)take((size_t)MP * 1024 * 4);
  size_t offB = off;
  p.P = (float*)take((size_t)MP * ECP * 4);
  p.scan = (float*)take((size_t)6 * SCAN_STRIDE * 4);
  p.U = (float*)take((size_t)(SCAN_STRIDE + 30 * 512) * 4) + 30 * 512;
  p.Oraw = (float*)take((size_t)SCAN_STRIDE * 4);
  p.Gbuf = (float*)take((size_t)8 * NCH * 4096 * 4);
  p.Hbuf = (float*)take((size_t)8 * NCH * 4096 * 4);
  p.Sst = (float*)take((size_t)8 * NCH * 4096 * 4);
  off = offB;
  p.QKVG = (u16*)take((size_t)MP * OC * 2);
  p.AO = (float*)take((size_t)3 * SCAN_STRIDE * 4);
  p.LSE = (float*)take((size_t)3 * MT * 8 * 4);
  off = (size_t)900 << 20;
  p.bar = (unsigned*)take((size_t)XCD_BAR_WORDS * 4);
#if MEGA
  static int grid_blocks = 0;
  if (!grid_blocks) {
    int dev = 0, cus = 0, per_cu = 0;
    hipGetDevice(&dev);
    hipDeviceGetAttribute(&cus, hipDeviceAttributeMultiprocessorCount, dev);
    hipOccupancyMaxActiveBlocksPerMultiprocessor(&per_cu, mega_kernel, 256, 0);
    if (per_cu > 2) per_cu = 2;
    grid_blocks = cus * per_cu;
  }
  hipMemsetAsync(p.bar, 0, (size_t)XCD_BAR_WORDS * 4, stream);
  void* args[] = {&p};
  hipError_t e = hipLaunchCooperativeKernel((void*)mega_kernel, dim3(grid_blocks), dim3(256), args, 0, stream);
  if (e != hipSuccess) fprintf(stderr, "cooperative launch failed: %s (grid %d)\n", hipGetErrorString(e), grid_blocks);
#else
  const int G = 1024;
  phase_kernel<0><<<G, 256, 0, stream>>>(p);
  phase_kernel<1><<<G, 256, 0, stream>>>(p);
  phase_kernel<2><<<G, 256, 0, stream>>>(p);
  phase_kernel<3><<<G, 256, 0, stream>>>(p);
  phase_kernel<4><<<G, 256, 0, stream>>>(p);
  phase_kernel<5><<<G, 256, 0, stream>>>(p);
  phase_kernel<6><<<G, 256, 0, stream>>>(p);
  phase_kernel<7><<<G, 256, 0, stream>>>(p);
  phase_kernel<8><<<G, 256, 0, stream>>>(p);
  phase_kernel<9><<<G, 256, 0, stream>>>(p);
  phase_kernel<10><<<G, 256, 0, stream>>>(p);
  phase_kernel<11><<<G, 256, 0, stream>>>(p);
  phase_kernel<12><<<G, 256, 0, stream>>>(p);
#endif
}
```

Baseline: 1.531 ms.

## Permute QKV output layout per dilation, rework WKV scan, conv, sample attention

The odd-layer QKV GEMM epilogue now writes into per-section planes (Q/K/V per group, gate), with prompt rows permuted by dilation residue so that dilated attention reads contiguous rows. The RWKV scan moves to cumulative-decay prescaling, so the inner recurrence applies the decay only every 8 steps, and the per-row math is restructured into interleaved FMAs with DPP reductions. Scan pass2 drops its 4-deep macro prefetch for a simpler one-ahead prefetch. The conv+LayerNorm stage becomes wave-per-item with LDS staging, and sample attention is vectorised across 16-lane groups. Cache copies use nontemporal loads and stores. Prescaling by cumulative decay risks precision loss or overflow when decays are small over an 8-row span.

```diff
diff --git a/kernel.hip b/kernel.hip
--- a/kernel.hip
+++ b/kernel.hip
@@ -103,11 +103,11 @@
 __device__ void copy_cache(const float* __restrict__ src, float* __restrict__ dst, int bid, int nb) {
   constexpr int per_b = (W - 4) * 256;
   constexpr int total = 32 * per_b;
-  const float4* s4 = (const float4*)src;
-  float4* d4 = (float4*)dst;
+  const f32x4* s4 = (const f32x4*)src;
+  f32x4* d4 = (f32x4*)dst;
   const int stride = nb * 256;
   for (int i = bid * 256 + threadIdx.x; i < total; i += 4 * stride) {
-    float4 v[4];
+    f32x4 v[4];
     int o[4];
 #pragma unroll
     for (int k = 0; k < 4; ++k) {
@@ -115,11 +115,11 @@
       const int ii = min(idx, total - 1);
       const int b = ii / per_b, rem = ii - b * per_b;
       o[k] = idx < total ? b * (W * 256) + rem : -1;
-      v[k] = s4[b * (W * 256) + rem + 1024];
+      v[k] = __builtin_nontemporal_load(&s4[b * (W * 256) + rem + 1024]);
     }
 #pragma unroll
     for (int k = 0; k < 4; ++k)
-      if (o[k] >= 0) d4[o[k]] = v[k];
+      if (o[k] >= 0) __builtin_nontemporal_store(v[k], &d4[o[k]]);
   }
 }
 
@@ -157,6 +157,11 @@
   }
 }
 
+DEVI int qs_perm(int t, int g) {
+  const int lg = g * 2;
+  return t < T ? (t & ((1 << lg) - 1)) * (T >> lg) + (t >> lg) : t;
+}
+DEVI long qs_off(int sec, int row) { return ((long)sec * MP + row) * 512; }
 template <int EPI>
 __device__ void gemm_phase(const u16* __restrict__ A, const u16* __restrict__ Bt, int K, int nM, int nN,
                            float* __restrict__ C, int ldc, const float* __restrict__ res0,
@@ -313,7 +318,9 @@
         const int row = tm * 256 + wm * 128 + mi * 16 + lq * 4 + j;
         const int col = tn * 128 + wn * 64 + lr;
         if (EPI == 2) {
-          u16* cb = (u16*)C + (long)row * ldc + col;
+          const int sec = tn >> 2;
+          const int orow = sec < 9 ? qs_perm(row, sec % 3) : row;
+          u16* cb = (u16*)C + qs_off(sec, orow) + (tn & 3) * 128 + wn * 64 + lr;
           const float sc = (tn * 128 < 1536) ? 0.125f : 1.f;
 #pragma unroll
           for (int ni = 0; ni < 4; ++ni) cb[ni * 16] = f2bf(acc[mi][ni][j] * sc);
@@ -357,7 +364,8 @@
         else lad[r * 32 + cc - 32] = val;
       }
       __syncthreads();
-#pragma unroll 2
+      float cum = 1.f;
+#pragma unroll 4
       for (int r = 0; r < 8; ++r) {
         const int row = row0 + r, prow = prev_row(row);
         const float* pc = P + (long)row * ECP;
@@ -381,13 +389,16 @@
         float ss = wave_sum(kkv * kkv);
         kkv = kkv * fminf(__builtin_amdgcn_rsqf(ss), 1e12f);
         float kmod = kx * (1.f + (a - 1.f) * kac);
+        const float cprev = (r == 0 || (r == 4 && row0 >= T)) ? 1.f : cum;
+        cum = cprev * decay;
+        const float cinv = frcp(cum);
         float* so = p.scan + (long)row * 3072 + c;
-        so[0] = rr;
-        so[512] = decay;
-        so[1024] = kmod;
+        so[0] = rr * cum;
+        so[512] = cum;
+        so[1024] = kmod * cinv;
         so[1536] = vv;
-        so[2048] = kkv;
-        so[2560] = -(kkv * a);
+        so[2048] = kkv * cprev;
+        so[2560] = -(kkv * a) * cinv;
         p.U[(long)row * 512 + c] = cval * sigmoidf_(cglu);
       }
     }
@@ -453,11 +464,7 @@
     const float* cb = buf + (c & 1) * 6144;
     for (int s = 0; s < n; ++s) {
       const float* L = cb + s * 384;
-      f2 wv[4], kv[4], kkv[4], nbv[4], rv[4];
-      {
-        const float4 a = *(const float4*)(L + 64 + j0), b = *(const float4*)(L + 64 + j0 + 4);
-        wv[0] = (f2){a.x, a.y}; wv[1] = (f2){a.z, a.w}; wv[2] = (f2){b.x, b.y}; wv[3] = (f2){b.z, b.w};
-      }
+      f2 kv[4], kkv[4], nbv[4], rv[4];
       {
         const float4 a = *(const float4*)(L + 128 + j0), b = *(const float4*)(L + 128 + j0 + 4);
         kv[0] = (f2){a.x, a.y}; kv[1] = (f2){a.z, a.w}; kv[2] = (f2){b.x, b.y}; kv[3] = (f2){b.z, b.w};
@@ -482,22 +489,59 @@
         const float2 t = *(const float2*)(L + 192 + ib);
         vi[0] = t.x; vi[1] = t.y;
       }
-      float o[R];
-#pragma unroll
-      for (int rr = 0; rr < R; ++rr) {
-        f2 t = S[rr][0] * kkv[0] + S[rr][1] * kkv[1] + S[rr][2] * kkv[2] + S[rr][3] * kkv[3];
-        const float sum = row8_sum(t.x + t.y);
-        if (isG) {
-#pragma unroll
-          for (int q = 0; q < 4; ++q) S[rr][q] = S[rr][q] * wv[q] + nbv[q] * sum;
-        } else {
-#pragma unroll
-          for (int q = 0; q < 4; ++q) S[rr][q] = S[rr][q] * wv[q] + (kv[q] * vi[rr] + nbv[q] * sum);
-        }
-        if (OUT) {
-          f2 t2 = S[rr][0] * rv[0] + S[rr][1] * rv[1] + S[rr][2] * rv[2] + S[rr][3] * rv[3];
-          o[rr] = row8_sum(t2.x + t2.y);
-        }
+      float o[R], sum[R];
+      f2 t[R];
+#pragma unroll
+      for (int rr = 0; rr < R; ++rr) t[rr] = S[rr][0] * kkv[0];
+#pragma unroll
+      for (int rr = 0; rr < R; ++rr) t[rr] = __builtin_elementwise_fma(S[rr][1], kkv[1], t[rr]);
+#pragma unroll
+      for (int rr = 0; rr < R; ++rr) t[rr] = __builtin_elementwise_fma(S[rr][2], kkv[2], t[rr]);
+#pragma unroll
+      for (int rr = 0; rr < R; ++rr) t[rr] = __builtin_elementwise_fma(S[rr][3], kkv[3], t[rr]);
+#pragma unroll
+      for (int rr = 0; rr < R; ++rr) sum[rr] = t[rr].x + t[rr].y;
+#pragma unroll
+      for (int rr = 0; rr < R; ++rr) sum[rr] += dppf<0x141>(sum[rr]);
+#pragma unroll
+      for (int rr = 0; rr < R; ++rr) sum[rr] += dppf<0x4E>(sum[rr]);
+#pragma unroll
+      for (int rr = 0; rr < R; ++rr) sum[rr] += dppf<0xB1>(sum[rr]);
+      if (isG) {
+#pragma unroll
+        for (int q = 0; q < 4; ++q)
+#pragma unroll
+          for (int rr = 0; rr < R; ++rr) S[rr][q] = __builtin_elementwise_fma(nbv[q], (f2){sum[rr], sum[rr]}, S[rr][q]);
+      } else {
+#pragma unroll
+        for (int q = 0; q < 4; ++q)
+#pragma unroll
+          for (int rr = 0; rr < R; ++rr)
+            S[rr][q] = __builtin_elementwise_fma(kv[q], (f2){vi[rr], vi[rr]}, __builtin_elementwise_fma(nbv[q], (f2){sum[rr], sum[rr]}, S[rr][q]));
+      }
+      if (OUT) {
+#pragma unroll
+        for (int rr = 0; rr < R; ++rr) t[rr] = S[rr][0] * rv[0];
+#pragma unroll
+        for (int rr = 0; rr < R; ++rr) t[rr] = __builtin_elementwise_fma(S[rr][1], rv[1], t[rr]);
+#pragma unroll
+        for (int rr = 0; rr < R; ++rr) t[rr] = __builtin_elementwise_fma(S[rr][2], rv[2], t[rr]);
+#pragma unroll
+        for (int rr = 0; rr < R; ++rr) t[rr] = __builtin_elementwise_fma(S[rr][3], rv[3], t[rr]);
+#pragma unroll
+        for (int rr = 0; rr < R; ++rr) o[rr] = t[rr].x + t[rr].y;
+#pragma unroll
+        for (int rr = 0; rr < R; ++rr) o[rr] += dppf<0x141>(o[rr]);
+#pragma unroll
+        for (int rr = 0; rr < R; ++rr) o[rr] += dppf<0x4E>(o[rr]);
+#pragma unroll
+        for (int rr = 0; rr < R; ++rr) o[rr] += dppf<0xB1>(o[rr]);
+      }
+      if ((s & 7) == 7 || s == n - 1) {
+        const float4 a = *(const float4*)(L + 64 + j0), b = *(const float4*)(L + 64 + j0 + 4);
+        const f2 c0 = {a.x, a.y}, c1 = {a.z, a.w}, c2 = {b.x, b.y}, c3 = {b.z, b.w};
+#pragma unroll
+        for (int rr = 0; rr < R; ++rr) { S[rr][0] *= c0; S[rr][1] *= c1; S[rr][2] *= c2; S[rr][3] *= c3; }
       }
       if (OUT && cg == 0) {
         float* op = buf + 12288 + s * 64 + ib;
@@ -545,25 +589,6 @@
   }
 }
 
-#define P2_LOAD(G, HV, cc) { const int c_ = min((cc), NCH - 1); \
-    _Pragma("unroll") for (int u = 0; u < 16; ++u) G[u] = Gh[(long)c_ * 4096 + (q * 16 + u) * 64 + j]; \
-    HV = *(const float2*)(Hh + (long)c_ * 4096 + (i0 + oi) * 64 + oj); }
-#define P2_STEP(G, HV, cc) { \
-    *(float2*)(Sh + (long)(cc) * 4096 + (i0 + oi) * 64 + oj) = make_float2(s0, s1); \
-    sS[oj * 8 + oi] = s0; sS[(oj + 1) * 8 + oi] = s1; \
-    __syncthreads(); \
-    float acc[8]; \
-    _Pragma("unroll") for (int i = 0; i < 8; ++i) acc[i] = 0.f; \
-    _Pragma("unroll") for (int u = 0; u < 16; ++u) { \
-      const int jp = q * 16 + u; \
-      const float4 sa = *(const float4*)(sS + jp * 8), sb = *(const float4*)(sS + jp * 8 + 4); \
-      acc[0] += sa.x * G[u]; acc[1] += sa.y * G[u]; acc[2] += sa.z * G[u]; acc[3] += sa.w * G[u]; \
-      acc[4] += sb.x * G[u]; acc[5] += sb.y * G[u]; acc[6] += sb.z * G[u]; acc[7] += sb.w * G[u]; } \
-    _Pragma("unroll") for (int i = 0; i < 8; ++i) red[(q * 8 + i) * 64 + j] = acc[i]; \
-    __syncthreads(); \
-    s0 = HV.x; s1 = HV.y; \
-    _Pragma("unroll") for (int qq = 0; qq < 4; ++qq) { \
-      const float2 rv = *(const float2*)(red + (qq * 8 + oi) * 64 + oj); s0 += rv.x; s1 += rv.y; } }
 __device__ void scan_pass2(const Params& p, int item, char* smem) {
   float* sS = (float*)smem;
   float* red = sS + 512;
@@ -571,83 +596,103 @@
   const int h = item >> 3, i0 = (item & 7) * 8;
   const int oi = tid >> 5, oj = (tid & 31) * 2;
   float s0 = 0.f, s1 = 0.f;
+  float g[16], gn[16];
   const float* Gh = p.Gbuf + (long)h * NCH * 4096;
   const float* Hh = p.Hbuf + (long)h * NCH * 4096;
   float* Sh = p.Sst + (long)h * NCH * 4096;
-  float g0[16], g1[16], g2[16], g3[16];
-  float2 h0, h1, h2, h3;
-  P2_LOAD(g0, h0, 0) P2_LOAD(g1, h1, 1) P2_LOAD(g2, h2, 2)
+#pragma unroll
+  for (int u = 0; u < 16; ++u) g[u] = Gh[(q * 16 + u) * 64 + j];
+  float2 hv = *(const float2*)(Hh + (i0 + oi) * 64 + oj), hn = hv;
   __syncthreads();
-  for (int c = 0; c < NCH; c += 4) {
-    P2_LOAD(g3, h3, c + 3) P2_STEP(g0, h0, c)
-    P2_LOAD(g0, h0, c + 4) P2_STEP(g1, h1, c + 1)
-    P2_LOAD(g1, h1, c + 5) P2_STEP(g2, h2, c + 2)
-    P2_LOAD(g2, h2, c + 6) P2_STEP(g3, h3, c + 3)
+  for (int c = 0; c < NCH; ++c) {
+    *(float2*)(Sh + (long)c * 4096 + (i0 + oi) * 64 + oj) = make_float2(s0, s1);
+    sS[oj * 8 + oi] = s0;
+    sS[(oj + 1) * 8 + oi] = s1;
+    __syncthreads();
+    if (c + 1 < NCH) {
+#pragma unroll
+      for (int u = 0; u < 16; ++u) gn[u] = Gh[(long)(c + 1) * 4096 + (q * 16 + u) * 64 + j];
+      hn = *(const float2*)(Hh + (long)(c + 1) * 4096 + (i0 + oi) * 64 + oj);
+    }
+    float acc[8];
+#pragma unroll
+    for (int i = 0; i < 8; ++i) acc[i] = 0.f;
+#pragma unroll
+    for (int u = 0; u < 16; ++u) {
+      const int jp = q * 16 + u;
+      const float4 sa = *(const float4*)(sS + jp * 8), sb = *(const float4*)(sS + jp * 8 + 4);
+      acc[0] += sa.x * g[u]; acc[1] += sa.y * g[u]; acc[2] += sa.z * g[u]; acc[3] += sa.w * g[u];
+      acc[4] += sb.x * g[u]; acc[5] += sb.y * g[u]; acc[6] += sb.z * g[u]; acc[7] += sb.w * g[u];
+    }
+#pragma unroll
+    for (int i = 0; i < 8; ++i) red[(q * 8 + i) * 64 + j] = acc[i];
+    __syncthreads();
+    s0 = hv.x; s1 = hv.y;
+    hv = hn;
+#pragma unroll
+    for (int qq = 0; qq < 4; ++qq) {
+      const float2 rv = *(const float2*)(red + (qq * 8 + oi) * 64 + oj);
+      s0 += rv.x; s1 += rv.y;
+    }
+#pragma unroll
+    for (int u = 0; u < 16; ++u) g[u] = gn[u];
   }
   *(float2*)(p.wkv_p + h * 4096 + (i0 + oi) * 64 + oj) = make_float2(s0, s1);
 }
 
-DEVI void conv4(const Params& p, int row0, int ch, float& a0, float& a1, float& a2, float& a3) {
+DEVI void conv1(const Params& p, int row0, int ch, float (&a)[4]) {
   const bool prm = row0 < T;
-  const int b = (row0 - T) >> 2;
+  const int bb = (row0 - T) >> 2;
   const float* pb = p.U + (long)(row0 - 30) * 512 + ch;
-  const float* pa = prm ? pb : p.state_conv + (long)(b * 30) * 512 + ch;
+  const float* pa = prm ? pb : p.state_conv + (long)(bb * 30) * 512 + ch;
   float u[34];
-  const float cb = p.conv_b[ch];
-  a0 = cb; a1 = cb; a2 = cb; a3 = cb;
-#pragma unroll
-  for (int e = 0; e < 19; ++e) u[e] = pa[e * 512];
-#pragma unroll
-  for (int j = 0; j < 16; ++j) {
-    const float wv = p.conv_w[j * 512 + ch];
-    a0 += wv * u[j]; a1 += wv * u[j + 1]; a2 += wv * u[j + 2]; a3 += wv * u[j + 3];
-  }
-  asm volatile("" ::: "memory");
-#pragma unroll
-  for (int e = 19; e < 34; ++e) u[e] = (e < 30 ? pa : pb)[e * 512];
-#pragma unroll
-  for (int j = 16; j < 31; ++j) {
-    const float wv = p.conv_w[j * 512 + ch];
-    a0 += wv * u[j]; a1 += wv * u[j + 1]; a2 += wv * u[j + 2]; a3 += wv * u[j + 3];
-  }
-}
-__device__ void conv_item(const Params& p, int grp, char* smem) {
-  float* red = (float*)smem;
-  const int tid = threadIdx.x, lane = tid & 63, w = tid >> 6;
+#pragma unroll
+  for (int e = 0; e < 34; ++e) u[e] = (e < 30 ? pa : pb)[e * 512];
+  const float cb0 = p.conv_b[ch];
+#pragma unroll
+  for (int r = 0; r < 4; ++r) a[r] = cb0;
+#pragma unroll
+  for (int j = 0; j < 31; ++j) {
+    const float w0 = p.conv_w[j * 512 + ch];
+#pragma unroll
+    for (int r = 0; r < 4; ++r) a[r] += w0 * u[j + r];
+  }
+}
+__device__ void conv_wave_item(const Params& p, int grp, float* cbuf  ) {
+  const int lane = threadIdx.x & 63;
   const int row0 = grp * 4;
-  float acc[2][4];
-  conv4(p, row0, tid, acc[0][0], acc[0][1], acc[0][2], acc[0][3]);
-  asm volatile("" ::: "memory");
-  conv4(p, row0, tid + 256, acc[1][0], acc[1][1], acc[1][2], acc[1][3]);
-  float s[4];
-#pragma unroll
-  for (int r = 0; r < 4; ++r) s[r] = wave_sum(acc[0][r] + acc[1][r]);
-  __syncthreads();
-  if (lane == 0) { red[w * 4 + 0] = s[0]; red[w * 4 + 1] = s[1]; red[w * 4 + 2] = s[2]; red[w * 4 + 3] = s[3]; }
-  __syncthreads();
-  float mean[4];
-#pragma unroll
-  for (int r = 0; r < 4; ++r) mean[r] = (red[r] + red[4 + r] + red[8 + r] + red[12 + r]) * (1.f / 512.f);
-#pragma unroll
-  for (int r = 0; r < 4; ++r) {
-    float d0 = acc[0][r] - mean[r], d1 = acc[1][r] - mean[r];
-    s[r] = wave_sum(d0 * d0 + d1 * d1);
-  }
-  __syncthreads();
-  if (lane == 0) { red[w * 4 + 0] = s[0]; red[w * 4 + 1] = s[1]; red[w * 4 + 2] = s[2]; red[w * 4 + 3] = s[3]; }
-  __syncthreads();
-#pragma unroll
-  for (int hh = 0; hh < 2; ++hh) {
-    const int ch = tid + hh * 256;
+  float s0 = 0.f, s1 = 0.f, s2 = 0.f, s3 = 0.f;
+#pragma unroll 1
+  for (int c = 0; c < 8; ++c) {
+    float a[4];
+    conv1(p, row0, c * 64 + lane, a);
+    s0 += a[0]; s1 += a[1]; s2 += a[2]; s3 += a[3];
+    cbuf[(c * 4 + 0) * 64 + lane] = a[0]; cbuf[(c * 4 + 1) * 64 + lane] = a[1];
+    cbuf[(c * 4 + 2) * 64 + lane] = a[2]; cbuf[(c * 4 + 3) * 64 + lane] = a[3];
+  }
+  const float m0 = wave_sum(s0) * (1.f / 512.f), m1 = wave_sum(s1) * (1.f / 512.f), m2 = wave_sum(s2) * (1.f / 512.f),
+              m3 = wave_sum(s3) * (1.f / 512.f);
+  float q0 = 0.f, q1 = 0.f, q2 = 0.f, q3 = 0.f;
+#pragma unroll
+  for (int c = 0; c < 8; ++c) {
+    const float d0 = cbuf[(c * 4 + 0) * 64 + lane] - m0, d1 = cbuf[(c * 4 + 1) * 64 + lane] - m1,
+                d2 = cbuf[(c * 4 + 2) * 64 + lane] - m2, d3 = cbuf[(c * 4 + 3) * 64 + lane] - m3;
+    q0 += d0 * d0; q1 += d1 * d1; q2 += d2 * d2; q3 += d3 * d3;
+  }
+  const float r0 = rsqrtf(wave_sum(q0) * (1.f / 512.f) + 1e-5f), r1 = rsqrtf(wave_sum(q1) * (1.f / 512.f) + 1e-5f),
+              r2 = rsqrtf(wave_sum(q2) * (1.f / 512.f) + 1e-5f), r3 = rsqrtf(wave_sum(q3) * (1.f / 512.f) + 1e-5f);
+#pragma unroll 2
+  for (int c = 0; c < 8; ++c) {
+    const int ch = c * 64 + lane;
     const float lg = p.cln_g[ch], lb = p.cln_b[ch];
-#pragma unroll
-    for (int r = 0; r < 4; ++r) {
-      float var = (red[r] + red[4 + r] + red[8 + r] + red[12 + r]) * (1.f / 512.f);
-      float rstd = rsqrtf(var + 1e-5f);
-      float y = (acc[hh][r] - mean[r]) * rstd * lg + lb;
-      float gate = p.P[(long)(row0 + r) * ECP + 2624 + ch];
-      p.Y[(long)(row0 + r) * 1024 + ch] = f2bf(siluf_(y) * siluf_(gate));
-    }
+    const float y0 = (cbuf[(c * 4 + 0) * 64 + lane] - m0) * r0 * lg + lb, y1 = (cbuf[(c * 4 + 1) * 64 + lane] - m1) * r1 * lg + lb,
+                y2 = (cbuf[(c * 4 + 2) * 64 + lane] - m2) * r2 * lg + lb, y3 = (cbuf[(c * 4 + 3) * 64 + lane] - m3) * r3 * lg + lb;
+    const float g0 = p.P[(long)(row0 + 0) * ECP + 2624 + ch], g1 = p.P[(long)(row0 + 1) * ECP + 2624 + ch],
+                g2 = p.P[(long)(row0 + 2) * ECP + 2624 + ch], g3 = p.P[(long)(row0 + 3) * ECP + 2624 + ch];
+    p.Y[(long)(row0 + 0) * 1024 + ch] = f2bf(siluf_(y0) * siluf_(g0));
+    p.Y[(long)(row0 + 1) * 1024 + ch] = f2bf(siluf_(y1) * siluf_(g1));
+    p.Y[(long)(row0 + 2) * 1024 + ch] = f2bf(siluf_(y2) * siluf_(g2));
+    p.Y[(long)(row0 + 3) * 1024 + ch] = f2bf(siluf_(y3) * siluf_(g3));
   }
 }
 
@@ -660,7 +705,8 @@
     const int b = it >> 3, h = it & 7;
     scan_chunk<2, false>(p, h, T + b * 4, 4, p.state_wkv + (long)it * 4096, p.wkv_s + (long)it * 4096, nullptr, smem);
   }
-  for (int g = bid; g < MT / 4; g += nb) conv_item(p, g, smem);
+  __syncthreads();
+  for (int g = bid * 4 + (threadIdx.x >> 6); g < MT / 4; g += nb * 4) conv_wave_item(p, g, (float*)smem + (threadIdx.x >> 6) * 2048);
 }
 __device__ void phaseD2(const Params& p, int bid, int nb, char* smem) {
   if (bid < 64) { scan_pass2(p, bid, smem); return; }
@@ -728,7 +774,7 @@
 }
 
 DEVI float bf2f(u16 v) { return __uint_as_float((unsigned)v << 16); }
-struct AttnItem { int g, dil, h, c, l0, qoff; };
+struct AttnItem { int g, dil, h, c, l0, qoff; long rbase; };
 DEVI AttnItem attn_decode(int item) {
   AttnItem a;
   a.g = item >> 11;
@@ -740,6 +786,7 @@
   a.c = cl / nlb;
   a.l0 = (cl - a.c * nlb) * 64;
   a.qoff = a.g * 512 + a.h * 64;
+  a.rbase = (long)a.c * (T / a.dil);
   return a;
 }
 DEVI void attn_load_qk(const Params& p, const AttnItem& a, uint4& rq0, uint4& rq1, uint4 (&rk)[6]) {
@@ -747,15 +794,15 @@
   const u16* __restrict__ Q = p.QKVG;
   {
     const int row = tid >> 3, cc = tid & 7;
-    rq0 = *(const uint4*)(Q + ((long)(a.l0 + row) * a.dil + a.c) * OC + a.qoff + cc * 8);
-    rq1 = *(const uint4*)(Q + ((long)(a.l0 + row + 32) * a.dil + a.c) * OC + a.qoff + cc * 8);
+    rq0 = *(const uint4*)(Q + ((long)a.g * MP + a.rbase + a.l0 + row) * 512 + a.h * 64 + cc * 8);
+    rq1 = *(const uint4*)(Q + ((long)a.g * MP + a.rbase + a.l0 + row + 32) * 512 + a.h * 64 + cc * 8);
   }
 #pragma unroll
   for (int i = 0; i < 6; ++i) {
     const int ch = tid + i * 256, row = ch >> 3, cc = ch & 7;
     const int lp = a.l0 - 128 + row;
     rk[i] = make_uint4(0u, 0u, 0u, 0u);
-    if (lp >= 0) rk[i] = *(const uint4*)(Q + ((long)lp * a.dil + a.c) * OC + 1536 + a.qoff + cc * 8);
+    if (lp >= 0) rk[i] = *(const uint4*)(Q + ((long)(3 + a.g) * MP + a.rbase + lp) * 512 + a.h * 64 + cc * 8);
   }
 }
 DEVI void attn_load_v(const Params& p, const AttnItem& a, uint4 (&rv)[8]) {
@@ -769,7 +816,7 @@
       const int ki = kq * 4 + u, lp = a.l0 - 128 + ki;
       rv[i * 4 + u] = make_uint4(0u, 0u, 0u, 0u);
       if (task < 416 && ki < 192 && lp >= 0)
-        rv[i * 4 + u] = *(const uint4*)(Q + ((long)lp * a.dil + a.c) * OC + 3072 + a.qoff + dq * 8);
+        rv[i * 4 + u] = *(const uint4*)(Q + ((long)(6 + a.g) * MP + a.rbase + lp) * 512 + a.h * 64 + dq * 8);
     }
   }
 }
@@ -883,59 +930,58 @@
   }
 }
 
+DEVI float4 us4_to_f4(ushort4 v) { return make_float4(bf2f(v.x), bf2f(v.y), bf2f(v.z), bf2f(v.w)); }
 __device__ void attn_sample_item(const Params& p, int witem, float* sp) {
-  const int lane = threadIdx.x & 63;
+  const int lane = threadIdx.x & 63, l16 = lane & 15, kq = lane >> 4;
   const int h = witem & 7, g = (witem >> 3) % 3, bs = witem / 24, b = bs >> 2, s = bs & 3;
   const int dil = g == 0 ? 1 : (g == 1 ? 4 : 16);
   const int W = g == 0 ? 128 : (g == 1 ? 512 : 2048);
   const float* cache = g == 0 ? p.cache0 : (g == 1 ? p.cache1 : p.cache2);
   const int row = T + b * 4 + s;
-  const u16* q = p.QKVG + (long)row * OC + g * 512 + h * 64;
-  float sc[3];
-#pragma unroll
-  for (int u = 0; u < 3; ++u) {
-    int j = lane + u * 64;
-    sc[u] = -1e30f;
-    if (j <= 128) {
-      int idx = W + s - dil * j;
-      float d = 0.f;
-      if (idx >= W) {
-        const u16* kp = p.QKVG + (long)(T + b * 4 + idx - W) * OC + 1536 + g * 512 + h * 64;
-#pragma unroll 4
-        for (int f = 0; f < 64; ++f) d += bf2f(kp[f]) * bf2f(q[f]);
-      } else {
-        const float* kp = cache + ((long)(b * W + idx) * 2) * 512 + h * 64;
-#pragma unroll 4
-        for (int f = 0; f < 16; ++f) {
-          float4 kv = *(const float4*)(kp + f * 4);
-          ushort4 qv = *(const ushort4*)(q + f * 4);
-          d += kv.x * bf2f(qv.x) + kv.y * bf2f(qv.y) + kv.z * bf2f(qv.z) + kv.w * bf2f(qv.w);
-        }
-      }
-      sc[u] = d;
-    }
-  }
-  float mx = wave_max(fmaxf(fmaxf(sc[0], sc[1]), sc[2]));
-  float sm = 0.f;
-#pragma unroll
-  for (int u = 0; u < 3; ++u) {
-    int j = lane + u * 64;
-    float pe = j <= 128 ? __expf(sc[u] - mx) : 0.f;
-    sm += pe;
-    if (j <= 128) sp[j] = pe;
-  }
-  sm = wave_sum(sm);
+  const float4 q4 = us4_to_f4(*(const ushort4*)(p.QKVG + qs_off(g, row) + h * 64 + l16 * 4));
+  const int jstart = g == 0 ? s + 1 : 1;
+  for (int j = 0; j < jstart; ++j) {
+    const float4 k4 = us4_to_f4(*(const ushort4*)(p.QKVG + qs_off(3 + g, row - dil * j) + h * 64 + l16 * 4));
+    const float sc = row16_sum(k4.x * q4.x + k4.y * q4.y + k4.z * q4.z + k4.w * q4.w);
+    if (lane == 0) sp[j] = sc;
+  }
+  const float* cbase = cache + (long)b * W * 1024 + h * 64 + l16 * 4;
+#pragma unroll 11
+  for (int jj = 0; jj < 33; ++jj) {
+    const int j = jstart + jj * 4 + kq, jc = min(j, 128), idx = W + s - dil * jc;
+    const float4 k4 = *(const float4*)(cbase + (long)idx * 1024);
+    const float sc = row16_sum(k4.x * q4.x + k4.y * q4.y + k4.z * q4.z + k4.w * q4.w);
+    if (l16 == 0 && j <= 128) sp[j] = sc;
+  }
   __builtin_amdgcn_s_waitcnt(0);
   __builtin_amdgcn_wave_barrier();
-  float o = 0.f;
-  for (int j = 0; j <= 128; ++j) {
-    int idx = W + s - dil * j;
-    float vv;
-    if (idx >= W) vv = bf2f(p.QKVG[(long)(T + b * 4 + idx - W) * OC + 3072 + g * 512 + h * 64 + lane]);
-    else vv = cache[((long)(b * W + idx) * 2 + 1) * 512 + h * 64 + lane];
-    o += sp[j] * vv;
-  }
-  p.AO[((long)g * MT + row) * 512 + h * 64 + lane] = o / sm;
+  const float a0 = sp[lane], a1 = sp[lane + 64], a2 = lane == 0 ? sp[128] : -1e30f;
+  const float mx = wave_max(fmaxf(fmaxf(a0, a1), a2));
+  const float e0 = __expf(a0 - mx), e1 = __expf(a1 - mx), e2 = lane == 0 ? __expf(a2 - mx) : 0.f;
+  const float sm = wave_sum(e0 + e1 + e2);
+  __builtin_amdgcn_wave_barrier();
+  sp[lane] = e0; sp[lane + 64] = e1;
+  if (lane == 0) sp[128] = e2;
+  __builtin_amdgcn_s_waitcnt(0);
+  __builtin_amdgcn_wave_barrier();
+  float4 acc = make_float4(0.f, 0.f, 0.f, 0.f);
+  for (int j = 0; j < jstart; ++j) {
+    const float4 v4 = us4_to_f4(*(const ushort4*)(p.QKVG + qs_off(6 + g, row - dil * j) + h * 64 + l16 * 4));
+    const float pj = kq == 0 ? sp[j] : 0.f;
+    acc.x += pj * v4.x; acc.y += pj * v4.y; acc.z += pj * v4.z; acc.w += pj * v4.w;
+  }
+#pragma unroll 11
+  for (int jj = 0; jj < 33; ++jj) {
+    const int j = jstart + jj * 4 + kq, jc = min(j, 128), idx = W + s - dil * jc;
+    const float4 v4 = *(const float4*)(cbase + (long)idx * 1024 + 512);
+    const float pj = j <= 128 ? sp[jc] : 0.f;
+    acc.x += pj * v4.x; acc.y += pj * v4.y; acc.z += pj * v4.z; acc.w += pj * v4.w;
+  }
+  acc.x += __shfl_xor(acc.x, 16); acc.y += __shfl_xor(acc.y, 16); acc.z += __shfl_xor(acc.z, 16); acc.w += __shfl_xor(acc.w, 16);
+  acc.x += __shfl_xor(acc.x, 32); acc.y += __shfl_xor(acc.y, 32); acc.z += __shfl_xor(acc.z, 32); acc.w += __shfl_xor(acc.w, 32);
+  const float inv = 1.f / sm;
+  if (kq == 0)
+    *(float4*)(p.AO + ((long)g * MT + row) * 512 + h * 64 + l16 * 4) = make_float4(acc.x * inv, acc.y * inv, acc.z * inv, acc.w * inv);
   if (lane == 0) p.LSE[((long)g * MT + row) * 8 + h] = mx + __logf(sm);
   __builtin_amdgcn_wave_barrier();
 }
@@ -958,11 +1004,11 @@
   for (int i = bid * 256 + threadIdx.x; i < np + ns; i += nb * 256) {
     if (i < np) {
       int r = i >> 8, rem = i & 255, kv = rem >> 7, c4 = rem & 127;
-      ((float4*)kvp)[i] = bf4_to_f4(*(const uint2*)(Q + (long)(T - W + r) * OC + 1536 + kv * 1536 + g * 512 + c4 * 4));
+      ((float4*)kvp)[i] = bf4_to_f4(*(const uint2*)(Q + qs_off(3 + kv * 3 + g, qs_perm(T - W + r, g)) + c4 * 4));
     } else {
       int q = i - np, bs = q >> 8, rem = q & 255, kv = rem >> 7, c4 = rem & 127, b = bs >> 2, s = bs & 3;
       ((float4*)kvs)[((long)(b * W + W - 4 + s) * 2 + kv) * 128 + c4] =
-          bf4_to_f4(*(const uint2*)(Q + (long)(T + bs) * OC + 1536 + kv * 1536 + g * 512 + c4 * 4));
+          bf4_to_f4(*(const uint2*)(Q + qs_off(3 + kv * 3 + g, T + bs) + c4 * 4));
     }
   }
 }
@@ -979,7 +1025,7 @@
     float4 a0 = ((const float4*)p.AO)[(long)row * 128 + c4];
     float4 a1 = ((const float4*)p.AO)[((long)MT + row) * 128 + c4];
     float4 a2 = ((const float4*)p.AO)[((long)2 * MT + row) * 128 + c4];
-    float4 gt = bf4_to_f4(*(const uint2*)(p.QKVG + (long)row * OC + 4608 + c4 * 4));
+    float4 gt = bf4_to_f4(*(const uint2*)(p.QKVG + qs_off(9, row) + c4 * 4));
     ushort4 ob;
     ob.x = f2bf((e0 * a0.x + e1 * a1.x + e2 * a2.x) * siluf_(gt.x));
     ob.y = f2bf((e0 * a0.y + e1 * a1.y + e2 * a2.y) * siluf_(gt.y));
```

After: 1.451 ms. 5.3% less time.
